# Kernel optimization log

Measured on AMD Instinct MI355X. Metric: run time of the kernel, lower is better.

The kernel has to match this reference:

```python
"""Hybrid interleaved autoregressive decoder trunk: DEPTH post-norm (DeepNorm) layers.

Layer i uses token mixer (i mod 4): 0 differential attention, 1 forgetting attention (FoX),
2 multi-head latent attention (MLA, decoupled rotary key), 3 MoBA block-sparse attention.
Every layer is followed by a gated MLP with a causal depthwise width-3 convolution on the gate branch.
Residual update: x <- LayerNorm(alpha * x + sublayer(x)), alpha = (2*DEPTH)^(1/4).

Inputs:  x (BATCH, SEQ, D_MODEL) float32, positions (BATCH, SEQ) int32, per-mixer weights stacked
         over the layers that use that mixer, FFN / LayerNorm weights stacked over DEPTH.
Output:  (BATCH, SEQ, D_MODEL).
"""
import math
import jax, jax.numpy as jnp
from jax import lax

D_MODEL = 1024
BATCH = 2
SEQ = 8192
DEPTH = 4

N_MIXERS = 4
ROPE_THETA = 500000.0
Q_BLOCK = 128
LN_EPS = 1e-5
RMS_EPS = 1e-6
MAX_POS_OFFSET = 4096
DIFF_HEADS = 8
DIFF_HEAD_DIM = 64
FOX_HEADS = 16
FOX_HEAD_DIM = 64
MLA_HEADS = 16
MLA_NOPE = 64
MLA_ROPE = 32
MLA_V = 64
MLA_Q_RANK = 384
MLA_KV_RANK = 256
MOBA_HEADS = 16
MOBA_HEAD_DIM = 64
MOBA_BLOCK = 256
MOBA_TOPK = 3
MOBA_Q_CHUNK = 32
PARTIAL_ROT = 64 // 4
D_FF = 2816
CONV_WIDTH = 3
DEEPNORM_ALPHA = (2 * DEPTH) ** 0.25
DEEPNORM_BETA = (8 * DEPTH) ** -0.25


def _n_uses(m):
    return len(range(m, DEPTH, N_MIXERS))


def diff_lambda_init(layer):
    return 0.8 - 0.6 * math.exp(-0.3 * layer)


def layer_norm(x, g, b):
    xf = x.astype(jnp.float32)
    mu = xf.mean(-1, keepdims=True)
    var = jnp.square(xf - mu).mean(-1, keepdims=True)
    y = (xf - mu) * lax.rsqrt(var + LN_EPS) * g.astype(jnp.float32) + b.astype(jnp.float32)
    return y.astype(x.dtype)


def rms_norm(x, g):
    xf = x.astype(jnp.float32)
    y = xf * lax.rsqrt(jnp.mean(xf * xf, -1, keepdims=True) + RMS_EPS) * g.astype(jnp.float32)
    return y.astype(x.dtype)


def rotary_angles(positions, rot_dim):
    inv_freq = ROPE_THETA ** (-jnp.arange(0, rot_dim, 2, dtype=jnp.float32) / rot_dim)
    ang = positions.astype(jnp.float32)[..., None] * inv_freq
    return jnp.cos(ang), jnp.sin(ang)


def apply_rotary(x, cos, sin, rot_dim):
    expand = (1,) * (x.ndim - 3)
    cos = cos.reshape(cos.shape[:2] + expand + cos.shape[-1:])
    sin = sin.reshape(sin.shape[:2] + expand + sin.shape[-1:])
    half = rot_dim // 2
    xr = x[..., :rot_dim].astype(jnp.float32)
    x1, x2 = xr[..., :half], xr[..., half:]
    rot = jnp.concatenate([x1 * cos - x2 * sin, x2 * cos + x1 * sin], -1).astype(x.dtype)
    return jnp.concatenate([rot, x[..., rot_dim:]], -1)


def causal_mask(q_start, q_len, k_len):
    q_idx = q_start + jnp.arange(q_len)
    k_idx = jnp.arange(k_len)
    return k_idx[None, :] <= q_idx[:, None]


def masked_softmax(scores, mask):
    s = jnp.where(mask, scores.astype(jnp.float32), -jnp.inf)
    return jax.nn.softmax(s, axis=-1)


def sweep_query_blocks(block_fn, seq, block):
    starts = jnp.arange(seq // block) * block
    out = lax.map(block_fn, starts)
    n, b, blk, f = out.shape
    return out.transpose(1, 0, 2, 3).reshape(b, n * blk, f)


def diff_attention(x, cos, sin, w_qkv, lam_q1, lam_k1, lam_q2, lam_k2, subln_g, w_o, lambda_init):
    B, S, _ = x.shape
    H, d = DIFF_HEADS, DIFF_HEAD_DIM
    q, k, v = jnp.split(x @ w_qkv, 3, axis=-1)
    q = apply_rotary(q.reshape(B, S, H, 2, d), cos, sin, PARTIAL_ROT).transpose(0, 2, 3, 1, 4)
    k = apply_rotary(k.reshape(B, S, H, 2, d), cos, sin, PARTIAL_ROT).transpose(0, 2, 3, 1, 4)
    v = v.reshape(B, S, H, 2 * d).transpose(0, 2, 1, 3)
    f32 = jnp.float32
    lam = (jnp.exp(jnp.sum(lam_q1.astype(f32) * lam_k1.astype(f32)))
           - jnp.exp(jnp.sum(lam_q2.astype(f32) * lam_k2.astype(f32))) + lambda_init)
    scale = d ** -0.5

    def block(start):
        qb = lax.dynamic_slice_in_dim(q, start, Q_BLOCK, axis=3)
        s = jnp.einsum('bhcqd,bhckd->bhcqk', qb, k) * scale
        p = masked_softmax(s, causal_mask(start, Q_BLOCK, S))
        a = (p[:, :, 0] - lam * p[:, :, 1]).astype(v.dtype)
        o = jnp.einsum('bhqk,bhkd->bqhd', a, v)
        o = rms_norm(o, subln_g) * (1.0 - lambda_init)
        return o.reshape(B, Q_BLOCK, H * 2 * d)

    return sweep_query_blocks(block, S, Q_BLOCK) @ w_o


def forgetting_attention(x, w_in, b_f, w_o):
    B, S, _ = x.shape
    H, d = FOX_HEADS, FOX_HEAD_DIM
    q, k, v, f_logit = jnp.split(x @ w_in, [H * d, 2 * H * d, 3 * H * d], axis=-1)
    q = q.reshape(B, S, H, d).transpose(0, 2, 1, 3)
    k = k.reshape(B, S, H, d).transpose(0, 2, 1, 3)
    v = v.reshape(B, S, H, d).transpose(0, 2, 1, 3)
    log_f = jax.nn.log_sigmoid((f_logit + b_f).astype(jnp.float32))
    c = jnp.cumsum(log_f, axis=1).transpose(0, 2, 1)
    scale = d ** -0.5

    def block(start):
        qb = lax.dynamic_slice_in_dim(q, start, Q_BLOCK, axis=2)
        cb = lax.dynamic_slice_in_dim(c, start, Q_BLOCK, axis=2)
        s = (jnp.einsum('bhqd,bhkd->bhqk', qb, k).astype(jnp.float32) * scale
             + cb[..., :, None] - c[..., None, :])
        p = masked_softmax(s, causal_mask(start, Q_BLOCK, S)).astype(v.dtype)
        o = jnp.einsum('bhqk,bhkd->bqhd', p, v)
        return o.reshape(B, Q_BLOCK, H * d)

    return sweep_query_blocks(block, S, Q_BLOCK) @ w_o


def latent_attention(x, cos, sin, w_down, q_norm_g, kv_norm_g, w_uq, w_ukv, w_o):
    B, S, _ = x.shape
    H = MLA_HEADS
    c_q, c_kv, k_rope = jnp.split(x @ w_down, [MLA_Q_RANK, MLA_Q_RANK + MLA_KV_RANK], axis=-1)
    c_q = rms_norm(c_q, q_norm_g)
    c_kv = rms_norm(c_kv, kv_norm_g)
    q = (c_q @ w_uq).reshape(B, S, H, MLA_NOPE + MLA_ROPE)
    q_nope = q[..., :MLA_NOPE].transpose(0, 2, 1, 3)
    q_rope = apply_rotary(q[..., MLA_NOPE:], cos, sin, MLA_ROPE).transpose(0, 2, 1, 3)
    kv = (c_kv @ w_ukv).reshape(B, S, H, MLA_NOPE + MLA_V)
    k_nope = kv[..., :MLA_NOPE].transpose(0, 2, 1, 3)
    v = kv[..., MLA_NOPE:].transpose(0, 2, 1, 3)
    k_rope = apply_rotary(k_rope, cos, sin, MLA_ROPE)
    scale = (MLA_NOPE + MLA_ROPE) ** -0.5

    def block(start):
        qn = lax.dynamic_slice_in_dim(q_nope, start, Q_BLOCK, axis=2)
        qr = lax.dynamic_slice_in_dim(q_rope, start, Q_BLOCK, axis=2)
        s = (jnp.einsum('bhqd,bhkd->bhqk', qn, k_nope)
             + jnp.einsum('bhqr,bkr->bhqk', qr, k_rope)) * scale
        p = masked_softmax(s, causal_mask(start, Q_BLOCK, S)).astype(v.dtype)
        o = jnp.einsum('bhqk,bhkd->bqhd', p, v)
        return o.reshape(B, Q_BLOCK, H * MLA_V)

    return sweep_query_blocks(block, S, Q_BLOCK) @ w_o


def moba_attention(x, cos, sin, w_qkv, w_o):
    B, S, _ = x.shape
    H, d, BS, QC = MOBA_HEADS, MOBA_HEAD_DIM, MOBA_BLOCK, MOBA_Q_CHUNK
    q, k, v = jnp.split(x @ w_qkv, 3, axis=-1)
    q = apply_rotary(q.reshape(B, S, H, d), cos, sin, PARTIAL_ROT).transpose(0, 2, 1, 3)
    k = apply_rotary(k.reshape(B, S, H, d), cos, sin, PARTIAL_ROT).transpose(0, 2, 1, 3)
    v = v.reshape(B, S, H, d).transpose(0, 2, 1, 3)
    nb = -(-S // BS)
    pad = nb * BS - S
    k_blocks = jnp.pad(k, ((0, 0), (0, 0), (0, pad), (0, 0))).reshape(B, H, nb, BS, d)
    v_blocks = jnp.pad(v, ((0, 0), (0, 0), (0, pad), (0, 0))).reshape(B, H, nb, BS, d)
    k_mean = k_blocks.astype(jnp.float32).mean(axis=3).astype(k.dtype)
    topk = min(MOBA_TOPK, max(nb - 1, 1))
    bidx = jnp.arange(B)[:, None, None, None]
    hidx = jnp.arange(H)[None, :, None, None]
    scale = d ** -0.5

    def chunk(start):
        qc = lax.dynamic_slice_in_dim(q, start, QC, axis=2)
        cur = start // BS
        gate = jnp.einsum('bhqd,bhnd->bhqn', qc, k_mean).astype(jnp.float32)
        gate = jnp.where(jnp.arange(nb) < cur, gate, -jnp.inf)
        _, idx = lax.top_k(gate, topk)
        sel_ok = idx < cur
        k_sel = k_blocks[bidx, hidx, idx]
        v_sel = v_blocks[bidx, hidx, idx]
        s_sel = jnp.einsum('bhqd,bhqnkd->bhqnk', qc, k_sel).reshape(B, H, QC, topk * BS)
        k_own = lax.dynamic_index_in_dim(k_blocks, cur, axis=2, keepdims=False)
        v_own = lax.dynamic_index_in_dim(v_blocks, cur, axis=2, keepdims=False)
        s_own = jnp.einsum('bhqd,bhkd->bhqk', qc, k_own)
        own_mask = (cur * BS + jnp.arange(BS))[None, :] <= (start + jnp.arange(QC))[:, None]
        s = jnp.concatenate([s_sel, s_own], -1) * scale
        mask = jnp.concatenate([jnp.repeat(sel_ok, BS, axis=-1),
                                jnp.broadcast_to(own_mask, (B, H, QC, BS))], -1)
        p = masked_softmax(s, mask).astype(v.dtype)
        p_sel = p[..., :topk * BS].reshape(B, H, QC, topk, BS)
        o = (jnp.einsum('bhqnk,bhqnkd->bqhd', p_sel, v_sel)
             + jnp.einsum('bhqk,bhkd->bqhd', p[..., topk * BS:], v_own))
        return o.reshape(B, QC, H * d)

    return sweep_query_blocks(chunk, S, QC) @ w_o


def conv_ffn(x, w_in, conv_w, conv_b, w_out):
    gate, up = jnp.split(x @ w_in, 2, axis=-1)
    gate = lax.conv_general_dilated(
        gate, conv_w[:, None, :], window_strides=(1,), padding=[(CONV_WIDTH - 1, 0)],
        dimension_numbers=('NWC', 'WIO', 'NWC'), feature_group_count=D_FF) + conv_b
    return (jax.nn.silu(gate) * up) @ w_out


def setup_inputs(seed: int = 0) -> dict:
    key = jax.random.key(seed)
    keys = iter(jax.random.split(key, 32))
    f32 = jnp.float32

    def normal(shape, std):
        return std * jax.random.normal(next(keys), shape, f32)

    def gain(shape):
        return 1.0 + normal(shape, 0.02)

    n_diff, n_fox, n_mla, n_moba = [_n_uses(m) for m in range(N_MIXERS)]
    D = D_MODEL
    beta = DEEPNORM_BETA
    x = normal((BATCH, SEQ, D), 1.0)
    offset = jax.random.randint(next(keys), (BATCH, 1), 0, MAX_POS_OFFSET, dtype=jnp.int32)
    positions = jnp.arange(SEQ, dtype=jnp.int32)[None, :] + offset
    diff_w = DIFF_HEADS * 2 * DIFF_HEAD_DIM
    fox_w = FOX_HEADS * FOX_HEAD_DIM
    moba_w = MOBA_HEADS * MOBA_HEAD_DIM
    return {
        'x': x,
        'positions': positions,
        'diff_w_qkv': normal((n_diff, D, 3 * diff_w), D ** -0.5),
        'diff_lambda_q1': normal((n_diff, DIFF_HEAD_DIM), 0.1),
        'diff_lambda_k1': normal((n_diff, DIFF_HEAD_DIM), 0.1),
        'diff_lambda_q2': normal((n_diff, DIFF_HEAD_DIM), 0.1),
        'diff_lambda_k2': normal((n_diff, DIFF_HEAD_DIM), 0.1),
        'diff_subln_g': gain((n_diff, 2 * DIFF_HEAD_DIM)),
        'diff_w_o': normal((n_diff, diff_w, D), beta * diff_w ** -0.5),
        'fox_w_in': normal((n_fox, D, 3 * fox_w + FOX_HEADS), D ** -0.5),
        'fox_b_f': jax.random.uniform(next(keys), (n_fox, FOX_HEADS), f32, 1.0, 5.0),
        'fox_w_o': normal((n_fox, fox_w, D), beta * fox_w ** -0.5),
        'mla_w_down': normal((n_mla, D, MLA_Q_RANK + MLA_KV_RANK + MLA_ROPE), D ** -0.5),
        'mla_q_norm_g': gain((n_mla, MLA_Q_RANK)),
        'mla_kv_norm_g': gain((n_mla, MLA_KV_RANK)),
        'mla_w_uq': normal((n_mla, MLA_Q_RANK, MLA_HEADS * (MLA_NOPE + MLA_ROPE)), MLA_Q_RANK ** -0.5),
        'mla_w_ukv': normal((n_mla, MLA_KV_RANK, MLA_HEADS * (MLA_NOPE + MLA_V)), MLA_KV_RANK ** -0.5),
        'mla_w_o': normal((n_mla, MLA_HEADS * MLA_V, D), beta * (MLA_HEADS * MLA_V) ** -0.5),
        'moba_w_qkv': normal((n_moba, D, 3 * moba_w), D ** -0.5),
        'moba_w_o': normal((n_moba, moba_w, D), beta * moba_w ** -0.5),
        'ffn_w_in': normal((DEPTH, D, 2 * D_FF), D ** -0.5),
        'ffn_conv_w': normal((DEPTH, CONV_WIDTH, D_FF), CONV_WIDTH ** -0.5),
        'ffn_conv_b': normal((DEPTH, D_FF), 0.02),
        'ffn_w_out': normal((DEPTH, D_FF, D), beta * D_FF ** -0.5),
        'ln1_g': gain((DEPTH, D)),
        'ln1_b': normal((DEPTH, D), 0.02),
        'ln2_g': gain((DEPTH, D)),
        'ln2_b': normal((DEPTH, D), 0.02),
    }


def reference(x, positions, diff_w_qkv, diff_lambda_q1, diff_lambda_k1, diff_lambda_q2, diff_lambda_k2,
              diff_subln_g, diff_w_o, fox_w_in, fox_b_f, fox_w_o, mla_w_down, mla_q_norm_g, mla_kv_norm_g,
              mla_w_uq, mla_w_ukv, mla_w_o, moba_w_qkv, moba_w_o, ffn_w_in, ffn_conv_w, ffn_conv_b,
              ffn_w_out, ln1_g, ln1_b, ln2_g, ln2_b):
    cos_p, sin_p = rotary_angles(positions, PARTIAL_ROT)
    cos_m, sin_m = rotary_angles(positions, MLA_ROPE)
    h = x
    for i in range(DEPTH):
        m, u = i % N_MIXERS, i // N_MIXERS
        if m == 0:
            y = diff_attention(h, cos_p, sin_p, diff_w_qkv[u], diff_lambda_q1[u], diff_lambda_k1[u],
                               diff_lambda_q2[u], diff_lambda_k2[u], diff_subln_g[u], diff_w_o[u],
                               diff_lambda_init(i))
        elif m == 1:
            y = forgetting_attention(h, fox_w_in[u], fox_b_f[u], fox_w_o[u])
        elif m == 2:
            y = latent_attention(h, cos_m, sin_m, mla_w_down[u], mla_q_norm_g[u], mla_kv_norm_g[u],
                                 mla_w_uq[u], mla_w_ukv[u], mla_w_o[u])
        else:
            y = moba_attention(h, cos_p, sin_p, moba_w_qkv[u], moba_w_o[u])
        h = layer_norm(DEEPNORM_ALPHA * h + y, ln1_g[i], ln1_b[i])
        f = conv_ffn(h, ffn_w_in[i], ffn_conv_w[i], ffn_conv_b[i], ffn_w_out[i])
        h = layer_norm(DEEPNORM_ALPHA * h + f, ln2_g[i], ln2_b[i])
    return h
```

## Files before the change

### kernel.hip

```cpp
#include <hip/hip_runtime.h>
#include <hip/hip_cooperative_groups.h>
#include <cstdio>
#include <cstdint>
namespace cg = cooperative_groups;
namespace pg8 {
#define PG8_LAS __attribute__((address_space(3)))
typedef unsigned short bf16_t;
typedef short bf16x8 __attribute__((ext_vector_type(8)));
typedef float f32x4 __attribute__((ext_vector_type(4)));
typedef unsigned u32x4 __attribute__((ext_vector_type(4)));
constexpr int BM = 256, BK = 64, HALF = 128, HTB = HALF * BK * 2  , STAGE_BYTES = 8 * HTB, NXCD = 8, WGM = 8;

__host__ __device__ __forceinline__ int lds_byte(int r, int c) { const int st = (r >> 4) * 2 + (c >> 5), rr = r & 15, cc = c & 31, ob = rr * 64 + cc * 2; return st * 1024 + (ob ^ (((ob >> 9) & 1) << 5)); }
__host__ __device__ __forceinline__ void stage_rc(int b, int& R, int& C) { const int st = b / 1024, sb = b % 1024, swz = sb ^ (((sb >> 9) & 1) << 5); R = (st >> 1) * 16 + swz / 64; C = (st & 1) * 32 + (swz % 64) / 2; }
__host__ __device__ __forceinline__ int perm32(int rho) { const int n = rho >> 4, i = rho & 15; return 8 * (i >> 2) + 4 * n + (i & 3); }

struct Unit { int pm, pn; };
struct Gemm { const bf16_t* A; const bf16_t* Bt; int M, N, K; int amode;
    __device__ __forceinline__ size_t arow(int pm) const { return amode ? (size_t)(254 * pm - 190 * (pm / 33)) : (size_t)pm * 256; } };

struct StaticOrder {
    int nM, nN, nwg, G, c;
    __host__ __device__ void init(int M, int N, int G_, int c_) { nM = M / BM; nN = N / BM; nwg = nM * nN; G = G_; c = c_; }
    __host__ __device__ bool next(int i, Unit& u) const {
        const long L = (long)i * G + c; if (L >= nwg) return false;
        int wgid = (int)L; { const int q = nwg / NXCD, r = nwg % NXCD, xcd = wgid % NXCD, off = wgid / NXCD; wgid = (xcd < r ? xcd * (q + 1) : r * (q + 1) + (xcd - r) * q) + off; }
        const int nig = WGM * nN, gid = wgid / nig, fm = gid * WGM, gsz = (nM - fm) < WGM ? (nM - fm) : WGM;
        u.pm = fm + ((wgid % nig) % gsz); u.pn = (wgid % nig) / gsz; return true;
    }
    __device__ __forceinline__ void a_ready(const Unit&) const {}
    __device__ __forceinline__ void done(const Unit&) const {}
};
__device__ __forceinline__ unsigned cvt_pk_bf16(float lo, float hi) { unsigned r; asm volatile("v_cvt_pk_bf16_f32 %0, %1, %2" : "=v"(r) : "v"(lo), "v"(hi)); return r; }
typedef float f32x2 __attribute__((ext_vector_type(2)));
template <class Epi, class Sched, bool ALIGN_EPI = false, bool SP2 = false>
__device__ __forceinline__ void gemm_phase(PG8_LAS unsigned char* lds, const Gemm g, const Sched& S, const Epi& E) {
    int tid_o = threadIdx.x; asm volatile("" : "+v"(tid_o)); const int tid = tid_o, wid = __builtin_amdgcn_readfirstlane(tid >> 6), lane = tid & 63, wr = wid >> 2, wc = wid & 3, fr = lane & 15, fq = lane >> 4;
    const int K = g.K, nt = K / BK;
    unsigned voffA[2], voffB[2];
#pragma unroll
    for (int i = 0; i < 2; ++i) { int R, C; stage_rc(tid * 16 + i * 8192, R, C); const int Rb = Epi::PERM ? ((R & ~31) + perm32(R & 31)) : R;
        voffA[i] = (unsigned)(R * K + C) * 2u; voffB[i] = (unsigned)(Rb * K + C) * 2u; }
    const size_t kstep = (size_t)(BK * 2);
    const size_t hstep = (size_t)HALF * K * 2;
    const size_t tstep = 2 * hstep;
    const unsigned ldsw = (unsigned)wid * 1024u;
    const int aoff = lds_byte(wr * 64 + fr, fq * 8), boff = lds_byte(wc * 32 + fr, fq * 8);
#define PG8_SA(b, h) (((b) * 2 + (h)) * HTB)
#define PG8_SB(b, h) ((4 + (b) * 2 + (h)) * HTB)
#define PG8_STAGE(bufoff, gbase, voff) do { _Pragma("unroll") for (int _i = 0; _i < 2; ++_i) \
        __builtin_amdgcn_global_load_lds((const unsigned*)((const char*)(gbase) + (voff)[_i]), (PG8_LAS unsigned*)(lds + (bufoff) + ldsw + _i * 8192), 16, 0, 0); } while (0)
#define PG8_LDA(dst, b, h) do { _Pragma("unroll") for (int m = 0; m < 4; ++m) _Pragma("unroll") for (int k = 0; k < 2; ++k) dst[m][k] = *(const PG8_LAS bf16x8*)(lds + PG8_SA(b, h) + aoff + m * 2048 + k * 1024); } while (0)
#define PG8_LDB(dst, b, h) do { _Pragma("unroll") for (int n = 0; n < 2; ++n) _Pragma("unroll") for (int k = 0; k < 2; ++k) dst[n][k] = *(const PG8_LAS bf16x8*)(lds + PG8_SB(b, h) + boff + n * 2048 + k * 1024); } while (0)
#define PG8_MMA(ai, bj, At, Bt) do { __builtin_amdgcn_s_setprio(1); _Pragma("unroll") for (int m = 0; m < 4; ++m) _Pragma("unroll") for (int n = 0; n < 2; ++n) _Pragma("unroll") for (int k = 0; k < 2; ++k) \
        acc[ai][bj][m][n] = __builtin_amdgcn_mfma_f32_16x16x32_bf16(Bt[n][k], At[m][k], acc[ai][bj][m][n], 0, 0, 0); __builtin_amdgcn_s_setprio(0); } while (0)
#define PG8_WAIT_V(n) asm volatile("s_waitcnt vmcnt(" #n ")" ::: "memory")
#define PG8_WAIT_L(n) asm volatile("s_waitcnt lgkmcnt(" #n ")" ::: "memory")
#define PG8_BAR __builtin_amdgcn_s_barrier()
#define PG8_SCHED __builtin_amdgcn_sched_barrier(0)
    Unit cur, nxt; int ui = 0;
    if (!S.next(0, cur)) return;
    f32x4 acc[2][2][4][2];
#pragma unroll
    for (int a = 0; a < 2; ++a)
#pragma unroll
        for (int b = 0; b < 2; ++b)
#pragma unroll
            for (int m = 0; m < 4; ++m)
#pragma unroll
                for (int n = 0; n < 2; ++n) acc[a][b][m][n] = (f32x4){0.f, 0.f, 0.f, 0.f};
    bf16x8 At[4][2], B0[2][2], B1[2][2];
    const char* cA = (const char*)g.A + g.arow(cur.pm) * (size_t)K * 2; const char* cB = (const char*)g.Bt + (size_t)cur.pn * tstep;
    S.a_ready(cur);
    if constexpr (SP2) {
        PG8_STAGE(PG8_SB(0, 0), cB, voffB); PG8_STAGE(PG8_SB(0, 1), cB + hstep, voffB); PG8_STAGE(PG8_SA(0, 0), cA, voffA); PG8_STAGE(PG8_SA(0, 1), cA + hstep, voffA);
        if (wr == 1) PG8_BAR;
        PG8_WAIT_V(2); PG8_BAR;
        PG8_STAGE(PG8_SB(1, 0), cB + kstep, voffB); PG8_STAGE(PG8_SA(1, 0), cA + kstep, voffA); PG8_STAGE(PG8_SB(1, 1), cB + hstep + kstep, voffB);
        PG8_WAIT_V(6); PG8_BAR;
    } else {
        PG8_STAGE(PG8_SB(0, 0), cB, voffB); PG8_STAGE(PG8_SA(0, 0), cA, voffA); PG8_STAGE(PG8_SB(0, 1), cB + hstep, voffB); PG8_STAGE(PG8_SA(0, 1), cA + hstep, voffA);
        if (wr == 1) PG8_BAR;
        PG8_WAIT_V(4); PG8_BAR;
        PG8_STAGE(PG8_SB(1, 0), cB + kstep, voffB); PG8_STAGE(PG8_SA(1, 0), cA + kstep, voffA); PG8_STAGE(PG8_SB(1, 1), cB + hstep + kstep, voffB);
        PG8_WAIT_V(6); PG8_BAR;
    }
    for (;;) {
        const bool has_next = S.next(ui + 1, nxt);
        const char* nA = has_next ? (const char*)g.A + g.arow(nxt.pm) * (size_t)K * 2 : cA; const char* nB = has_next ? (const char*)g.Bt + (size_t)nxt.pn * tstep : cB;
        for (int t = 0; t < nt; t += 2) {
            const bool last = (t == nt - 2);
            const char* a1 = cA + (size_t)(t + 1) * kstep;
            const char* a2 = last ? nA : cA + (size_t)(t + 2) * kstep; const char* b2 = last ? nB : cB + (size_t)(t + 2) * kstep;
            const char* a3 = a2 + kstep; const char* b3 = b2 + kstep;
            if (last && has_next) S.a_ready(nxt);
            if constexpr (SP2) {
            PG8_LDB(B0, 0, 0); PG8_LDB(B1, 0, 1); PG8_SCHED; PG8_LDA(At, 0, 0); PG8_STAGE(PG8_SA(1, 1), a1 + hstep, voffA);
            PG8_WAIT_V(8); PG8_WAIT_L(0); PG8_BAR; PG8_MMA(0, 0, At, B0); PG8_MMA(0, 1, At, B1); PG8_BAR; PG8_SCHED;
            PG8_LDA(At, 0, 1); PG8_STAGE(PG8_SB(0, 0), b2, voffB); PG8_STAGE(PG8_SB(0, 1), b2 + hstep, voffB); PG8_STAGE(PG8_SA(0, 0), a2, voffA);
            PG8_WAIT_V(8); PG8_WAIT_L(0); PG8_BAR; PG8_MMA(1, 0, At, B0); PG8_MMA(1, 1, At, B1); PG8_BAR; PG8_SCHED;
            PG8_LDB(B0, 1, 0); PG8_LDB(B1, 1, 1); PG8_SCHED; PG8_LDA(At, 1, 0); PG8_STAGE(PG8_SA(0, 1), a2 + hstep, voffA);
            PG8_WAIT_V(8); PG8_WAIT_L(0); PG8_BAR; PG8_MMA(0, 0, At, B0); PG8_MMA(0, 1, At, B1); PG8_BAR; PG8_SCHED;
            PG8_LDA(At, 1, 1); PG8_STAGE(PG8_SB(1, 0), b3, voffB); PG8_STAGE(PG8_SB(1, 1), b3 + hstep, voffB); PG8_STAGE(PG8_SA(1, 0), a3, voffA);
            PG8_WAIT_V(8); PG8_WAIT_L(0); PG8_BAR; PG8_MMA(1, 0, At, B0); PG8_MMA(1, 1, At, B1); PG8_BAR; PG8_SCHED;
            } else {
            PG8_LDB(B0, 0, 0); PG8_SCHED; PG8_LDA(At, 0, 0); PG8_STAGE(PG8_SA(1, 1), a1 + hstep, voffA);
            PG8_WAIT_L(8); PG8_BAR; PG8_WAIT_L(0); PG8_MMA(0, 0, At, B0); PG8_BAR; PG8_SCHED;
            PG8_LDB(B1, 0, 1); PG8_STAGE(PG8_SB(0, 0), b2, voffB);
            PG8_BAR; PG8_WAIT_L(0); PG8_MMA(0, 1, At, B1); PG8_BAR;
            PG8_LDA(At, 0, 1); PG8_STAGE(PG8_SA(0, 0), a2, voffA);
            PG8_BAR; PG8_WAIT_L(0); PG8_MMA(1, 0, At, B0); PG8_BAR; PG8_SCHED;
            PG8_STAGE(PG8_SB(0, 1), b2 + hstep, voffB);
            PG8_WAIT_V(6); PG8_BAR; PG8_MMA(1, 1, At, B1); PG8_BAR;
            PG8_LDB(B0, 1, 0); PG8_SCHED; PG8_LDA(At, 1, 0); PG8_STAGE(PG8_SA(0, 1), a2 + hstep, voffA);
            PG8_WAIT_L(8); PG8_BAR; PG8_WAIT_L(0); PG8_MMA(0, 0, At, B0); PG8_BAR; PG8_SCHED;
            PG8_LDB(B1, 1, 1); PG8_STAGE(PG8_SB(1, 0), b3, voffB);
            PG8_BAR; PG8_WAIT_L(0); PG8_MMA(0, 1, At, B1); PG8_BAR;
            PG8_LDA(At, 1, 1); PG8_STAGE(PG8_SA(1, 0), a3, voffA);
            PG8_BAR; PG8_WAIT_L(0); PG8_MMA(1, 0, At, B0); PG8_BAR; PG8_SCHED;
            PG8_STAGE(PG8_SB(1, 1), b3 + hstep, voffB);
            PG8_WAIT_V(6); PG8_BAR; PG8_MMA(1, 1, At, B1); PG8_BAR;
            }
        }
        if constexpr (ALIGN_EPI) { if (wr == 0) PG8_BAR; }
        if constexpr (!Epi::AFTER_DRAIN) { E(acc, cur, wr, wc, fr, fq); S.done(cur); }
        if (!has_next) break;
#pragma unroll
        for (int a = 0; a < 2; ++a)
#pragma unroll
            for (int b = 0; b < 2; ++b)
#pragma unroll
                for (int m = 0; m < 4; ++m)
#pragma unroll
                    for (int n = 0; n < 2; ++n) acc[a][b][m][n] = (f32x4){0.f, 0.f, 0.f, 0.f};
        cur = nxt; cA = nA; cB = nB; ++ui;
        if constexpr (ALIGN_EPI) { if (wr == 1) PG8_BAR; }
    }
    PG8_WAIT_V(0);
    if constexpr (!ALIGN_EPI) { if (wr == 0) PG8_BAR; }
    PG8_BAR;
    if constexpr (Epi::AFTER_DRAIN) { E.fused(acc, cur, wr, wc, fr, fq, lds, wid, lane); S.done(cur); }
#undef PG8_SA
#undef PG8_SB
#undef PG8_STAGE
#undef PG8_LDA
#undef PG8_LDB
#undef PG8_MMA
#undef PG8_WAIT_V
#undef PG8_WAIT_L
#undef PG8_BAR
#undef PG8_SCHED
}
}

constexpr int BATCH = 2, SEQ = 8192, DM = 1024, T = BATCH * SEQ, DFF = 2816;
constexpr float LN_EPS = 1e-5f, RMS_EPS = 1e-6f;
constexpr float ALPHA = 1.681792830507429f;
constexpr float LOG2E = 1.4426950408889634f;
#define LAS __attribute__((address_space(3)))
typedef unsigned short bf16_t;
typedef pg8::f32x4 f32x4;
typedef pg8::u32x4 u32x4;
typedef short bf16x8 __attribute__((ext_vector_type(8)));
typedef short s16x4 __attribute__((ext_vector_type(4)));
typedef float f32x16 __attribute__((ext_vector_type(16)));
typedef float f32x2_t __attribute__((ext_vector_type(2)));
typedef __bf16 bf16x2_t __attribute__((ext_vector_type(2)));
typedef unsigned u32x2 __attribute__((ext_vector_type(2)));

constexpr size_t MiB = 1u << 20;
constexpr size_t WS_CSP = 0;
constexpr size_t WS_CSM = 1 * MiB;
constexpr size_t WS_LOGF = 3 * MiB;
constexpr size_t WS_KM = 4 * MiB;
constexpr size_t WS_WT = 5 * MiB;
constexpr size_t WT_MIXA = WS_WT, WT_MIXB = WS_WT + 7 * MiB, WT_MIXC = WS_WT + 8 * MiB + 512 * 1024, WT_WO = WS_WT + 9 * MiB + 512 * 1024;
constexpr size_t WT_FIN = WS_WT + 11 * MiB + 512 * 1024, WT_FOUT = WS_WT + 22 * MiB + 512 * 1024;
constexpr size_t WS_HB = 33 * MiB + 8192;
constexpr size_t WS_ACT0 = 66 * MiB;
constexpr size_t WS_Q = WS_ACT0, WS_K = WS_ACT0 + 32 * MiB, WS_V = WS_ACT0 + 64 * MiB, WS_OC = WS_ACT0 + 96 * MiB, WS_AO = WS_ACT0 + 96 * MiB;
constexpr size_t WS_MQ = WS_ACT0, WS_MK = WS_ACT0 + 48 * MiB, WS_MV = WS_ACT0 + 96 * MiB, WS_MAO = WS_ACT0 + 128 * MiB, WS_CQ = WS_ACT0 + 160 * MiB, WS_CKV = WS_ACT0 + 172 * MiB;
constexpr size_t WS_FACT = WS_ACT0;
constexpr size_t WS_END = 256 * MiB;
static_assert(WS_CKV + (size_t)T * 256 * 2 <= WS_END && WS_OC + (size_t)2 * T * 1024 * 2 <= WS_END, "ws map");

constexpr int RING_BYTES = 131072, LDS_XB = RING_BYTES + 1024, LDS_BYTES = 147456;
constexpr int ATT_EXTRA = 98304;

struct Params { const void* in[28]; float* out; unsigned char* ws; };

__device__ __forceinline__ unsigned pk2(float lo, float hi) { f32x2_t v = {lo, hi}; bf16x2_t b = __builtin_convertvector(v, bf16x2_t); return __builtin_bit_cast(unsigned, b); }
__device__ __forceinline__ float bf2f(unsigned short h) { return __builtin_bit_cast(float, (unsigned)h << 16); }
__device__ __forceinline__ float bflo(unsigned w) { return __builtin_bit_cast(float, w << 16); }
__device__ __forceinline__ float bfhi(unsigned w) { return __builtin_bit_cast(float, w & 0xffff0000u); }
__device__ __forceinline__ float wave_sum(float v) {
#pragma unroll
    for (int o = 1; o < 64; o <<= 1) v += __shfl_xor(v, o);
    return v;
}
#define LDS_WAIT() asm volatile("s_waitcnt lgkmcnt(0)" ::: "memory")

namespace pg8 {
enum { EM_PLAIN = 0, EM_QKV_ROT = 1, EM_MLA_Q = 2, EM_MLA_KV = 3, EM_FOX = 4, EM_GU = 5 };
template <int MODE> struct EpiB {
    static constexpr bool PERM = true, AFTER_DRAIN = false;
    bf16_t* O0; long ostride; int ld; const float* cs; float* logf; const float* bf;
    __device__ __forceinline__ void operator()(const f32x4 (&acc)[2][2][4][2], const Unit& u, int wr, int wc, int fr, int fq) const {
        const int row0 = u.pm * BM + wr * 64 + fr;
        if (MODE == EM_FOX && u.pn == 12) {
            if (wc == 0 && fq < 2) {
#pragma unroll
                for (int ai = 0; ai < 2; ++ai)
#pragma unroll
                    for (int m = 0; m < 4; ++m) { const int row = row0 + ai * HALF + m * 16;
#pragma unroll
                        for (int n = 0; n < 2; ++n) { f32x4 o;
#pragma unroll
                            for (int e = 0; e < 4; ++e) { const float x = acc[ai][0][m][n][e] + bf[8 * fq + 4 * n + e];
                                o[e] = (x >= 0.f) ? -__logf(1.f + __expf(-x)) : (x - __logf(1.f + __expf(x))); }
                            *(f32x4*)(logf + (size_t)row * 16 + 8 * fq + 4 * n) = o; } }
            }
            return;
        }
#pragma unroll
        for (int bj = 0; bj < 2; ++bj) {
            const int cbase = u.pn * BM + bj * HALF + wc * 32;
            bf16_t* dst; int cc, ldd = ld; bool rotp = false, rotm = false;
            if (MODE == EM_PLAIN || MODE == EM_QKV_ROT || MODE == EM_FOX) { const int t = cbase >> 10; dst = O0 + (long)t * ostride; cc = cbase - (t << 10) + 8 * fq; rotp = (MODE == EM_QKV_ROT) && t < 2 && ((cbase & 63) == 0); }
            else if (MODE == EM_MLA_Q) { dst = O0; cc = cbase + 8 * fq; rotm = ((cbase >> 5) % 3) == 2; }
            else if (MODE == EM_MLA_KV) { const int h = cbase >> 7, j = cbase & 127; if (j < 64) { dst = O0; cc = 96 * h + j + 8 * fq; ldd = 1536; } else { dst = O0 + ostride; cc = 64 * h + (j - 64) + 8 * fq; ldd = 1024; } }
            else { dst = O0; cc = cbase + 8 * fq; }
#pragma unroll
            for (int ai = 0; ai < 2; ++ai)
#pragma unroll
                for (int m = 0; m < 4; ++m) {
                    const int row = row0 + ai * HALF + m * 16;
                    f32x4 v0 = acc[ai][bj][m][0], v1 = acc[ai][bj][m][1];
                    if (rotp) {
                        f32x4 o0, o1;
#pragma unroll
                        for (int e = 0; e < 4; ++e) { o0[e] = __shfl_xor(v0[e], 16); o1[e] = __shfl_xor(v1[e], 16); }
                        const f32x4 c0 = *(const f32x4*)(cs + (size_t)row * 16), c1 = *(const f32x4*)(cs + (size_t)row * 16 + 4), s0 = *(const f32x4*)(cs + (size_t)row * 16 + 8), s1 = *(const f32x4*)(cs + (size_t)row * 16 + 12);
                        const float sg = (fq == 0) ? -1.f : 1.f;
                        if (fq < 2) { v0 = v0 * c0 + sg * (o0 * s0); v1 = v1 * c1 + sg * (o1 * s1); }
                    }
                    if (rotm) {
                        f32x4 o0, o1;
#pragma unroll
                        for (int e = 0; e < 4; ++e) { o0[e] = __shfl_xor(v0[e], 32); o1[e] = __shfl_xor(v1[e], 32); }
                        const int f0 = 8 * (fq & 1);
                        const f32x4 c0 = *(const f32x4*)(cs + (size_t)row * 32 + f0), c1 = *(const f32x4*)(cs + (size_t)row * 32 + f0 + 4), s0 = *(const f32x4*)(cs + (size_t)row * 32 + 16 + f0), s1 = *(const f32x4*)(cs + (size_t)row * 32 + 16 + f0 + 4);
                        const float sg = (fq < 2) ? -1.f : 1.f;
                        v0 = v0 * c0 + sg * (o0 * s0); v1 = v1 * c1 + sg * (o1 * s1);
                    }
                    u32x4 w; w.x = pk2(v0[0], v0[1]); w.y = pk2(v0[2], v0[3]); w.z = pk2(v1[0], v1[1]); w.w = pk2(v1[2], v1[3]);
                    *(u32x4*)(dst + (size_t)row * ldd + cc) = w;
                    asm volatile("" ::: "memory");
                }
        }
    }
};
struct EpiF {
    static constexpr bool PERM = false, AFTER_DRAIN = false;
    const float* base; float* out; int ldc; float alpha;
    __device__ __forceinline__ void operator()(const f32x4 (&acc)[2][2][4][2], const Unit& u, int wr, int wc, int fr, int fq) const {
        const int row0 = u.pm * BM + wr * 64 + fr, col0 = u.pn * BM + wc * 32 + 4 * fq;
#pragma unroll
        for (int ai = 0; ai < 2; ++ai)
#pragma unroll
            for (int m = 0; m < 4; ++m) { const size_t off = (size_t)(row0 + ai * HALF + m * 16) * ldc + col0;
#pragma unroll
                for (int bj = 0; bj < 2; ++bj)
#pragma unroll
                    for (int n = 0; n < 2; ++n) { f32x4 v = acc[ai][bj][m][n]; if (base) v = v + alpha * *(const f32x4*)(base + off + bj * HALF + n * 16); *(f32x4*)(out + off + bj * HALF + n * 16) = v; }
                asm volatile("" ::: "memory"); }
    }
};
struct EpiConv {
    static constexpr bool PERM = true, AFTER_DRAIN = false;
    bf16_t* act; const float* cw; const float* cb; PG8_LAS float* xb;
    __device__ __forceinline__ void operator()(const f32x4 (&acc)[2][2][4][2], const Unit& u, int wr, int wc, int fr, int fq) const {
        const int lane = 16 * fq + fr;
        if (fr >= 14) {
#pragma unroll
            for (int ai = 0; ai < 2; ++ai)
#pragma unroll
                for (int n = 0; n < 2; ++n) *(PG8_LAS f32x4*)(xb + ((2 * ai + wr) * 2 + (fr - 14)) * 128 + 32 * wc + 8 * fq + 4 * n) = acc[ai][0][3][n];
        }
        asm volatile("s_waitcnt lgkmcnt(0)\n\ts_barrier" ::: "memory");
        const int b = u.pm / 33, i = u.pm % 33, tl0 = 254 * i - 2;
        const int fcol = u.pn * 128 + 32 * wc + 8 * fq;
        f32x4 w0[2], w1[2], w2[2], bb[2];
#pragma unroll
        for (int n = 0; n < 2; ++n) { w0[n] = *(const f32x4*)(cw + fcol + 4 * n); w1[n] = *(const f32x4*)(cw + DFF + fcol + 4 * n); w2[n] = *(const f32x4*)(cw + 2 * DFF + fcol + 4 * n); bb[n] = *(const f32x4*)(cb + fcol + 4 * n); }
#pragma unroll
        for (int ai = 0; ai < 2; ++ai)
#pragma unroll
            for (int m = 0; m < 4; ++m) {
                const int lr = ai * HALF + wr * 64 + m * 16 + fr, tl = tl0 + lr;
                const int G = 2 * ai + wr;
                u32x4 w;
#pragma unroll
                for (int n = 0; n < 2; ++n) {
                    const f32x4 g0 = acc[ai][0][m][n];
                    f32x4 a1, a2, b1, b2;
#pragma unroll
                    for (int e = 0; e < 4; ++e) { a1[e] = __shfl(g0[e], (lane + 63) & 63); a2[e] = __shfl(g0[e], (lane + 62) & 63); }
                    if (m > 0) {
#pragma unroll
                        for (int e = 0; e < 4; ++e) { const float pv = acc[ai][0][m > 0 ? m - 1 : 0][n][e]; b1[e] = __shfl(pv, (lane + 15) & 63); b2[e] = __shfl(pv, (lane + 14) & 63); }
                    } else if (G > 0) {
                        b1 = *(const PG8_LAS f32x4*)(xb + ((G - 1) * 2 + 1) * 128 + 32 * wc + 8 * fq + 4 * n);
                        b2 = *(const PG8_LAS f32x4*)(xb + ((G - 1) * 2 + (fr & 1)) * 128 + 32 * wc + 8 * fq + 4 * n);
                    } else { b1 = (f32x4){0.f, 0.f, 0.f, 0.f}; b2 = b1; }
                    f32x4 g1 = (fr >= 1) ? a1 : b1, g2 = (fr >= 2) ? a2 : b2;
                    if (tl < 1) g1 = (f32x4){0.f, 0.f, 0.f, 0.f};
                    if (tl < 2) g2 = (f32x4){0.f, 0.f, 0.f, 0.f};
                    const f32x4 cv = w2[n] * g0 + w1[n] * g1 + w0[n] * g2 + bb[n];
                    const f32x4 up = acc[ai][1][m][n];
                    f32x4 r;
#pragma unroll
                    for (int e = 0; e < 4; ++e) r[e] = cv[e] * __builtin_amdgcn_rcpf(1.f + __expf(-cv[e])) * up[e];
                    if (n == 0) { w.x = pk2(r[0], r[1]); w.y = pk2(r[2], r[3]); } else { w.z = pk2(r[0], r[1]); w.w = pk2(r[2], r[3]); }
                }
                if (lr >= 2 && tl < SEQ) *(u32x4*)(act + (size_t)(b * SEQ + tl) * DFF + fcol) = w;
                asm volatile("" ::: "memory");
            }
    }
};
}

namespace att {
__device__ __forceinline__ int crow(int r, int hi) { return (r & 3) + 8 * (r >> 2) + 4 * hi; }
typedef short v4i16_t __attribute__((ext_vector_type(4)));
__device__ __forceinline__ s16x4 vtr(const LAS unsigned char* p) { return __builtin_bit_cast(s16x4, __builtin_amdgcn_ds_read_tr16_b64_v4i16((LAS v4i16_t*)p)); }
__device__ __forceinline__ bf16x8 pack8(const f32x16& p, int b) {
    u32x4 w; w.x = pk2(p[b], p[b + 1]); w.y = pk2(p[b + 2], p[b + 3]); w.z = pk2(p[b + 4], p[b + 5]); w.w = pk2(p[b + 6], p[b + 7]);
    return __builtin_bit_cast(bf16x8, w);
}
template <int DQK, int DV, int MODE>
__device__ __forceinline__ void attn_unit(const bf16_t* Qh, int qp, const bf16_t* Kh, int kp, const bf16_t* Vh, int vp, bf16_t* Oh, int op, int qb, float sc,
                                          LAS unsigned char* lds, const LAS float* kbias, const LAS float* kmean) {
    constexpr int NQ = DQK / 16, NO = DV / 32, KBYTES = 64 * DQK * 2, VBYTES = 64 * DV * 2, NKP = DQK / 8, NVP = DV / 8;
    constexpr int NKR = (NKP + 7) / 8, NVR = NVP / 8;
    constexpr int OFF_K = 0, OFF_V = 2 * KBYTES, OFF_WS = OFF_V + 2 * VBYTES, OFF_OST = OFF_WS + 2048;
    static_assert(OFF_OST + 8 * 64 * DV <= (MODE == 0 ? RING_BYTES : ATT_EXTRA), "attention LDS map");
    int tid_o = threadIdx.x; asm volatile("" : "+v"(tid_o));
    const int tid = tid_o, lane = tid & 63, r32 = lane & 31, hi = lane >> 5;
    const int wid = __builtin_amdgcn_readfirstlane(tid >> 6);
    LAS float* wsf = (LAS float*)(lds + OFF_WS) + wid * 64;
    const int q0 = 256 * qb, qrel = 32 * wid + r32;
    const bf16_t* Qw = Qh + (size_t)(q0 + qrel) * qp;
    bf16x8 qr[NQ];
#pragma unroll
    for (int d0 = 0; d0 < NQ; ++d0) qr[d0] = *(const bf16x8*)(Qw + 16 * d0 + 8 * hi);
    unsigned selbits = 0u;
    if (MODE == 2) {
        float v0 = -INFINITY, v1 = -INFINITY, v2 = -INFINITY; int i0 = -1, i1 = -1, i2 = -1;
        for (int n = 0; n < qb; ++n) {
            float g = 0.f;
#pragma unroll
            for (int d0 = 0; d0 < NQ; ++d0)
#pragma unroll
                for (int e = 0; e < 8; ++e) g += bf2f((unsigned short)qr[d0][e]) * kmean[n * 64 + 16 * d0 + 8 * hi + e];
            g += __shfl_xor(g, 32);
            if (g > v0) { v2 = v1; i2 = i1; v1 = v0; i1 = i0; v0 = g; i0 = n; }
            else if (g > v1) { v2 = v1; i2 = i1; v1 = g; i1 = n; }
            else if (g > v2) { v2 = g; i2 = n; }
        }
        if (i0 >= 0) selbits |= 1u << i0;
        if (i1 >= 0) selbits |= 1u << i1;
        if (i2 >= 0) selbits |= 1u << i2;
    }
    float kbref = 0.f;
    if (MODE == 1) kbref = kbias[q0];
    float m_run = -1e30f, l_run = 0.f;
    f32x16 o[NO];
#pragma unroll
    for (int d0 = 0; d0 < NO; ++d0) o[d0] = f32x16{};
    const int NT = 4 * qb + 4;
    u32x4 kreg[NKR], vreg[NVR];
#define ATT_LOAD(j) do { \
    _Pragma("unroll") for (int i_ = 0; i_ < NKR; ++i_) { const int c_ = wid + 8 * i_; if (c_ < NKP) kreg[i_] = *(const u32x4*)(Kh + (size_t)(64 * (j) + lane) * kp + 8 * c_); } \
    _Pragma("unroll") for (int i_ = 0; i_ < NVR; ++i_) { const int p_ = wid + 8 * i_; const int row_ = 16 * (p_ & 3) + (lane >> 2), col_ = 32 * (p_ >> 2) + 8 * (lane & 3); \
        vreg[i_] = *(const u32x4*)(Vh + (size_t)(64 * (j) + row_) * vp + col_); } } while (0)
#define ATT_STORE(buf) do { \
    _Pragma("unroll") for (int i_ = 0; i_ < NKR; ++i_) { const int c_ = wid + 8 * i_; if (c_ < NKP) *(LAS u32x4*)(lds + OFF_K + (buf) * KBYTES + c_ * 1024 + lane * 16) = kreg[i_]; } \
    _Pragma("unroll") for (int i_ = 0; i_ < NVR; ++i_) { const int p_ = wid + 8 * i_; *(LAS u32x4*)(lds + OFF_V + (buf) * VBYTES + p_ * 1024 + lane * 16) = vreg[i_]; } } while (0)
    ATT_LOAD(0); ATT_STORE(0);
    __syncthreads();
    for (int j = 0; j < NT; ++j) {
        if (j + 1 < NT) ATT_LOAD(j + 1);
        const int jb = j - (NT - 4);
        bool active = true, need = true;
        if (jb >= 0 && 64 * jb > 32 * wid + 31) active = false;
        if (MODE == 2 && jb < 0) { need = ((selbits >> (j >> 2)) & 1u) != 0u; if (!__any(need)) active = false; }
        if (active) {
            const LAS unsigned char* Kb = lds + OFF_K + (j & 1) * KBYTES;
            const LAS unsigned char* Vb = lds + OFF_V + (j & 1) * VBYTES;
            f32x16 p0 = f32x16{}, p1 = f32x16{};
#pragma unroll
            for (int d0 = 0; d0 < NQ; ++d0) {
                const bf16x8 a0 = *(const LAS bf16x8*)(Kb + (2 * d0 + hi) * 1024 + r32 * 16);
                const bf16x8 a1 = *(const LAS bf16x8*)(Kb + (2 * d0 + hi) * 1024 + r32 * 16 + 512);
                p0 = __builtin_amdgcn_mfma_f32_32x32x16_bf16(a0, qr[d0], p0, 0, 0, 0);
                p1 = __builtin_amdgcn_mfma_f32_32x32x16_bf16(a1, qr[d0], p1, 0, 0, 0);
            }
            if (MODE == 1) {
#pragma unroll
                for (int g = 0; g < 4; ++g) {
                    const f32x4 b0 = *(const LAS f32x4*)(kbias + 64 * j + 4 * hi + 8 * g), b1 = *(const LAS f32x4*)(kbias + 64 * j + 32 + 4 * hi + 8 * g);
#pragma unroll
                    for (int e = 0; e < 4; ++e) { p0[4 * g + e] = p0[4 * g + e] * sc + (b0[e] - kbref); p1[4 * g + e] = p1[4 * g + e] * sc + (b1[e] - kbref); }
                }
            } else {
#pragma unroll
                for (int r = 0; r < 16; ++r) { p0[r] *= sc; p1[r] *= sc; }
            }
            if (jb >= 0) {
#pragma unroll
                for (int r = 0; r < 16; ++r) { const int kv = 64 * jb + crow(r, hi); if (kv > qrel) p0[r] = -INFINITY; if (kv + 32 > qrel) p1[r] = -INFINITY; }
            }
            if (MODE == 2 && jb < 0) {
                if (!need) {
#pragma unroll
                    for (int r = 0; r < 16; ++r) { p0[r] = -INFINITY; p1[r] = -INFINITY; }
                }
            }
            float mx = fmaxf(p0[0], p1[0]);
#pragma unroll
            for (int r = 1; r < 16; ++r) mx = fmaxf(mx, fmaxf(p0[r], p1[r]));
            mx = fmaxf(mx, __shfl_xor(mx, 32));
            const float m_new = fmaxf(m_run, mx);
            const float alpha = __builtin_amdgcn_exp2f(m_run - m_new);
            m_run = m_new;
            float ls = 0.f;
#pragma unroll
            for (int r = 0; r < 16; ++r) { p0[r] = __builtin_amdgcn_exp2f(p0[r] - m_new); p1[r] = __builtin_amdgcn_exp2f(p1[r] - m_new); ls += p0[r] + p1[r]; }
            l_run = l_run * alpha + ls;
            if (!__all(alpha == 1.0f)) {
                if (hi == 0) wsf[r32] = alpha;
#pragma unroll
                for (int r = 0; r < 16; ++r) { const float a = wsf[crow(r, hi)];
#pragma unroll
                    for (int d0 = 0; d0 < NO; ++d0) o[d0][r] *= a; }
            }
            bf16x8 pa[4];
            pa[0] = pack8(p0, 0); pa[1] = pack8(p0, 8); pa[2] = pack8(p1, 0); pa[3] = pack8(p1, 8);
            const LAS unsigned char* vpb = Vb + ((lane >> 4) & 1) * 32 + (lane & 3) * 8 + (4 * hi + ((lane & 15) >> 2)) * 64;
#pragma unroll
            for (int d0 = 0; d0 < NO; ++d0)
#pragma unroll
                for (int ks = 0; ks < 4; ++ks) {
                    const s16x4 lo = vtr(vpb + d0 * 4096 + ks * 1024), hh = vtr(vpb + d0 * 4096 + ks * 1024 + 512);
                    const bf16x8 bfr = (bf16x8){lo[0], lo[1], lo[2], lo[3], hh[0], hh[1], hh[2], hh[3]};
                    o[d0] = __builtin_amdgcn_mfma_f32_32x32x16_bf16(pa[ks], bfr, o[d0], 0, 0, 0);
                }
        }
        if (j + 1 < NT) ATT_STORE((j + 1) & 1);
        __syncthreads();
    }
#undef ATT_LOAD
#undef ATT_STORE
    const float lt = l_run + __shfl_xor(l_run, 32);
    if (hi == 0) wsf[32 + r32] = 1.0f / lt;
    LAS bf16_t* stg = (LAS bf16_t*)(lds + OFF_OST) + wid * 32 * DV;
#pragma unroll
    for (int r = 0; r < 16; ++r) { const int orow = crow(r, hi); const float rl = wsf[32 + orow];
#pragma unroll
        for (int d0 = 0; d0 < NO; ++d0) stg[orow * DV + d0 * 32 + r32] = (bf16_t)(pk2(o[d0][r] * rl, 0.f) & 0xffffu); }
    LDS_WAIT();
    bf16_t* Ow = Oh + (size_t)(q0 + 32 * wid) * op;
#pragma unroll
    for (int i = 0; i < DV / 16; ++i) { const int idx = i * 64 + lane, row = idx / (DV / 8), ch = idx % (DV / 8);
        const u32x4 v = *(const LAS u32x4*)(stg + row * DV + ch * 8); *(u32x4*)(Ow + (size_t)row * op + ch * 8) = v; }
    LDS_WAIT();
}
}

__device__ __forceinline__ void tr_item(const float* W, int ldw, bf16_t* WT, int K, int k0, int n0, int drow0, LAS float* scr, int lane) {
#pragma unroll 8
    for (int i = 0; i < 32; ++i) { const int kk = 2 * i + (lane >> 5); scr[kk * 33 + (lane & 31)] = W[(size_t)(k0 + kk) * ldw + n0 + (lane & 31)]; }
    LDS_WAIT(); asm volatile("" ::: "memory");
    const int c = lane & 7;
#pragma unroll
    for (int j = 0; j < 4; ++j) { const int n = (lane >> 3) + 8 * j; const LAS float* s = scr + (8 * c) * 33 + n;
        u32x4 o; o.x = pk2(s[0 * 33], s[1 * 33]); o.y = pk2(s[2 * 33], s[3 * 33]); o.z = pk2(s[4 * 33], s[5 * 33]); o.w = pk2(s[6 * 33], s[7 * 33]);
        *(u32x4*)(WT + (size_t)(drow0 + n) * K + k0 + 8 * c) = o; }
    LDS_WAIT(); asm volatile("" ::: "memory");
}
__device__ __forceinline__ int ffn_perm(int n0) { return n0 < DFF ? (n0 >> 7) * 256 + (n0 & 127) : ((n0 - DFF) >> 7) * 256 + 128 + ((n0 - DFF) & 127); }
#define TRJ(Wp, LDW, KK, NC, WTp, PERMF) { const int ni_ = ((KK) / 64) * ((NC) / 32); if (r >= 0 && r < ni_) { const int nblk_ = (NC) / 32, kb_ = r / nblk_, nb_ = r % nblk_; \
    jW = (Wp); jld = (LDW); jK = (KK); jk0 = 64 * kb_; jn0 = 32 * nb_; jdr = (PERMF) ? ffn_perm(jn0) : jn0; jWT = (WTp); r = -1; } else if (r >= 0) r -= ni_; }

__device__ __forceinline__ void convert_weights(const Params& P, int layer, LAS unsigned char* lds, int gw, int NGW, int wid, int lane, int gtid, int GT) {
    LAS float* scr = (LAS float*)(lds + wid * 16384);
    unsigned char* ws = P.ws;
    const float* fin = (const float*)P.in[20] + (size_t)layer * DM * 2 * DFF;
    const float* fout = (const float*)P.in[23] + (size_t)layer * DFF * DM;
    bf16_t* wfin = (bf16_t*)(ws + WT_FIN); bf16_t* wfout = (bf16_t*)(ws + WT_FOUT);
    bf16_t* wa = (bf16_t*)(ws + WT_MIXA); bf16_t* wb = (bf16_t*)(ws + WT_MIXB); bf16_t* wc = (bf16_t*)(ws + WT_MIXC); bf16_t* wo = (bf16_t*)(ws + WT_WO);
    constexpr int NI_F = 16 * 176 + 44 * 32;
    const int nmix = (layer == 2) ? (16 * 21 + 6 * 48 + 4 * 64 + 512) : (1536 + 512);
    for (int it = gw; it < NI_F + nmix; it += NGW) {
        int r = it;
        const float* jW = nullptr; bf16_t* jWT = nullptr; int jld = 0, jK = 0, jk0 = 0, jn0 = 0, jdr = 0;
        TRJ(fin, 2 * DFF, DM, 2 * DFF, wfin, 1)
        TRJ(fout, DM, DFF, DM, wfout, 0)
        if (layer == 0) { TRJ((const float*)P.in[2], 3072, 1024, 3072, wa, 0) TRJ((const float*)P.in[8], 1024, 1024, 1024, wo, 0) }
        else if (layer == 1) { TRJ((const float*)P.in[9], 3088, 1024, 3072, wa, 0) TRJ((const float*)P.in[11], 1024, 1024, 1024, wo, 0) }
        else if (layer == 2) { TRJ((const float*)P.in[12], 672, 1024, 672, wa, 0) TRJ((const float*)P.in[15], 1536, 384, 1536, wb, 0) TRJ((const float*)P.in[16], 2048, 256, 2048, wc, 0) TRJ((const float*)P.in[17], 1024, 1024, 1024, wo, 0) }
        else { TRJ((const float*)P.in[18], 3072, 1024, 3072, wa, 0) TRJ((const float*)P.in[19], 1024, 1024, 1024, wo, 0) }
        if (jW) tr_item(jW, jld, jWT, jK, jk0, jn0, jdr, scr, lane);
    }
    if (layer == 1) {
        const float* w = (const float*)P.in[9];
        for (int e = gtid; e < 256 * 1024; e += GT) { const int n = e >> 10, k = e & 1023; const float v = (n < 16) ? w[(size_t)k * 3088 + 3072 + n] : 0.f; wa[(size_t)(3072 + n) * 1024 + k] = (bf16_t)(pk2(v, 0.f) & 0xffffu); }
    }
    if (layer == 2) {
        for (int e = gtid; e < 96 * 1024 / 8; e += GT) *(u32x4*)(wa + (size_t)672 * 1024 + (size_t)e * 8) = (u32x4){0u, 0u, 0u, 0u};
    }
}

__device__ __forceinline__ void sincos_d(double a, float& s, float& c) {
    const double k = rint(a * 0.63661977236758134308);
    double r = fma(-k, 1.57079632679489655800, a); r = fma(-k, 6.12323399573676603587e-17, r);
    const int q = (int)((long long)k & 3);
    const double r2 = r * r;
    const double sp = r * (1.0 + r2 * (-1.0 / 6 + r2 * (1.0 / 120 + r2 * (-1.0 / 5040 + r2 * (1.0 / 362880 + r2 * (-1.0 / 39916800 + r2 * (1.0 / 6227020800.0)))))));
    const double cp = 1.0 + r2 * (-0.5 + r2 * (1.0 / 24 + r2 * (-1.0 / 720 + r2 * (1.0 / 40320 + r2 * (-1.0 / 3628800 + r2 * (1.0 / 479001600 + r2 * (-1.0 / 87178291200.0)))))));
    const double ss = (q == 0) ? sp : (q == 1) ? cp : (q == 2) ? -sp : -cp;
    const double cc = (q == 0) ? cp : (q == 1) ? -sp : (q == 2) ? -cp : sp;
    s = (float)ss; c = (float)cc;
}
__device__ __forceinline__ double inv_freq_p(int i) {
    const double t[8] = {1.0, 0.19392274474868576, 0.03760603093086393, 0.007292664737217109, 0.001414213562373095, 0.0002742481756762073, 5.318295896944988e-05, 1.031338537721246e-05};
    double v = t[0];
#pragma unroll
    for (int j = 1; j < 8; ++j) v = (i == j) ? t[j] : v;
    return v;
}
__device__ __forceinline__ double inv_freq_m(int i) {
    const double t[16] = {1.0, 0.44036660267178046, 0.19392274474868576, 0.08539710028576561, 0.03760603093086393, 0.016560440080994446, 0.007292664737217109, 0.003211445994752591,
                          0.001414213562373095, 0.000622772421914596, 0.0002742481756762073, 0.00012076973741146504, 5.318295896944988e-05, 2.341999896140934e-05, 1.031338537721246e-05, 4.5416704806078695e-06};
    double v = t[0];
#pragma unroll
    for (int j = 1; j < 16; ++j) v = (i == j) ? t[j] : v;
    return v;
}

__device__ __forceinline__ void ln_row(const float* zrow, float* hrow, bf16_t* brow, const float* g, const float* b, int lane) {
    f32x4 v[4]; float s = 0.f;
#pragma unroll
    for (int j = 0; j < 4; ++j) { v[j] = *(const f32x4*)(zrow + 4 * lane + 256 * j); s += (v[j][0] + v[j][1]) + (v[j][2] + v[j][3]); }
    const float mean = wave_sum(s) * (1.f / DM); float s2 = 0.f;
#pragma unroll
    for (int j = 0; j < 4; ++j) { v[j] = v[j] - mean; s2 += (v[j][0] * v[j][0] + v[j][1] * v[j][1]) + (v[j][2] * v[j][2] + v[j][3] * v[j][3]); }
    const float rstd = 1.f / sqrtf(wave_sum(s2) * (1.f / DM) + LN_EPS);
#pragma unroll
    for (int j = 0; j < 4; ++j) { const f32x4 gg = *(const f32x4*)(g + 4 * lane + 256 * j), bb = *(const f32x4*)(b + 4 * lane + 256 * j);
        const f32x4 y = v[j] * rstd * gg + bb; *(f32x4*)(hrow + 4 * lane + 256 * j) = y;
        u32x2 w; w.x = pk2(y[0], y[1]); w.y = pk2(y[2], y[3]); *(u32x2*)(brow + 4 * lane + 256 * j) = w; }
}

template <int DQK, int DV, int MODE>
__device__ __forceinline__ void attn_phase(const bf16_t* Qh, int qp, const bf16_t* Kh, int kp, const bf16_t* Vh, int vp, bf16_t* Oh, int op, float sc, LAS unsigned char* lds, int s) {
    const LAS float* ex = (const LAS float*)(lds + ATT_EXTRA);
    for (int i = 0; i < 4; ++i) { const int qb = (i == 0) ? s : (i == 1) ? 15 - s : (i == 2) ? 16 + s : 31 - s;
#ifndef SKIP_ATT
        att::attn_unit<DQK, DV, MODE>(Qh, qp, Kh, kp, Vh, vp, Oh, op, qb, sc, lds, ex, ex);
#endif
    }
}

#define GEMM_PHASE(EPI_T, EPI, Aptr, Bptr, Mv, Nv, Kv, AMODE) do { int kv_ = (Kv); asm volatile("" : "+s"(kv_)); pg8::Gemm g_{(Aptr), (Bptr), (Mv), (Nv), kv_, (AMODE)}; pg8::StaticOrder S_; S_.init((Mv), (Nv), G, bx); \
    pg8::gemm_phase<EPI_T, pg8::StaticOrder, true, true>(lds, g_, S_, (EPI)); } while (0)

__global__ void __launch_bounds__(512, 2) mega_fwd(Params P) {
    extern __shared__ __attribute__((aligned(16))) unsigned char lds_raw[];
    LAS unsigned char* lds = (LAS unsigned char*)lds_raw;
    cg::grid_group grid = cg::this_grid();
    const int G = gridDim.x, bx = blockIdx.x;
    const int vcu = (bx % 8) * (G / 8) + bx / 8;
    const int NGW = G * 8, GT = G * 512;
#define IDS int tid = threadIdx.x; asm volatile("" : "+v"(tid)); const int lane = tid & 63, wid = __builtin_amdgcn_readfirstlane(tid >> 6), gw = bx * 8 + wid, gtid = bx * 512 + tid; (void)lane; (void)gw; (void)gtid;
    unsigned char* ws = P.ws;
    float* hf = P.out;
    const float* x = (const float*)P.in[0];
    const int* pos = (const int*)P.in[1];
    bf16_t* HB = (bf16_t*)(ws + WS_HB);
    float* CSP = (float*)(ws + WS_CSP); float* CSM = (float*)(ws + WS_CSM); float* LOGF = (float*)(ws + WS_LOGF); float* KM = (float*)(ws + WS_KM);
    bf16_t* WA = (bf16_t*)(ws + WT_MIXA); bf16_t* WB = (bf16_t*)(ws + WT_MIXB); bf16_t* WC = (bf16_t*)(ws + WT_MIXC); bf16_t* WO = (bf16_t*)(ws + WT_WO);
    bf16_t* WFIN = (bf16_t*)(ws + WT_FIN); bf16_t* WFOUT = (bf16_t*)(ws + WT_FOUT);
    bf16_t* FACT = (bf16_t*)(ws + WS_FACT);
    const int abh = vcu >> 3, as = vcu & 7, ab = abh >> 4, ahh = abh & 15;

    { IDS
    for (int e = gtid; e < T * 8; e += GT) { const int row = e >> 3, i = e & 7; float s, c; sincos_d((double)pos[row] * inv_freq_p(i), s, c); CSP[row * 16 + i] = c; CSP[row * 16 + 8 + i] = s; }
    for (int e = gtid; e < T * 16; e += GT) { const int row = e >> 4, i = e & 15; float s, c; sincos_d((double)pos[row] * inv_freq_m(i), s, c); CSM[row * 32 + i] = c; CSM[row * 32 + 16 + i] = s; }
    for (int e = gtid; e < T * DM / 8; e += GT) { const f32x4 a = *(const f32x4*)(x + (size_t)e * 8), b = *(const f32x4*)(x + (size_t)e * 8 + 4);
        u32x4 w; w.x = pk2(a[0], a[1]); w.y = pk2(a[2], a[3]); w.z = pk2(b[0], b[1]); w.w = pk2(b[2], b[3]); *(u32x4*)(HB + (size_t)e * 8) = w; }
    convert_weights(P, 0, lds, gw, NGW, wid, lane, gtid, GT); }
    grid.sync();

    for (int layer = 0; layer < 4; ++layer) {
        const float* hbase = (layer == 0) ? x : hf;
        const bf16_t* AO = nullptr;
        if (layer == 0) {
#ifndef SKIP_R1
            bf16_t* Q = (bf16_t*)(ws + WS_Q); bf16_t* K = (bf16_t*)(ws + WS_K); bf16_t* V = (bf16_t*)(ws + WS_V); bf16_t* OC = (bf16_t*)(ws + WS_OC);
            { pg8::EpiB<pg8::EM_QKV_ROT> E{Q, (long)(K - Q), 1024, CSP, nullptr, nullptr}; GEMM_PHASE(pg8::EpiB<pg8::EM_QKV_ROT>, E, HB, WA, T, 3072, 1024, 0); }
            grid.sync();
            { const size_t rb = (size_t)ab * SEQ * 1024;
              attn_phase<64, 128, 0>(Q + rb + ahh * 64, 1024, K + rb + ahh * 64, 1024, V + rb + (ahh >> 1) * 128, 1024, OC + (size_t)(ahh & 1) * T * 1024 + rb + (ahh >> 1) * 128, 1024, 0.125f * LOG2E, lds, as); }
            grid.sync();
            { IDS const float* lq1 = (const float*)P.in[3]; const float* lk1 = (const float*)P.in[4]; const float* lq2 = (const float*)P.in[5]; const float* lk2 = (const float*)P.in[6]; const float* sg = (const float*)P.in[7];
              const float d1 = wave_sum(lq1[lane] * lk1[lane]), d2 = wave_sum(lq2[lane] * lk2[lane]);
              const float lam = expf(d1) - expf(d2) + 0.2f;
              float gl[16];
#pragma unroll
              for (int e = 0; e < 16; ++e) gl[e] = sg[(lane & 7) * 16 + e] * 0.8f;
              bf16_t* AOw = Q;
              for (int row = gw; row < T; row += NGW) {
                  const u32x4* p1 = (const u32x4*)(OC + (size_t)row * 1024 + 16 * lane); const u32x4* p2 = (const u32x4*)(OC + (size_t)T * 1024 + (size_t)row * 1024 + 16 * lane);
                  const u32x4 a0 = p1[0], a1 = p1[1], b0 = p2[0], b1 = p2[1];
                  float v[16];
#pragma unroll
                  for (int e = 0; e < 4; ++e) { v[2 * e] = bflo(a0[e]) - lam * bflo(b0[e]); v[2 * e + 1] = bfhi(a0[e]) - lam * bfhi(b0[e]); v[8 + 2 * e] = bflo(a1[e]) - lam * bflo(b1[e]); v[8 + 2 * e + 1] = bfhi(a1[e]) - lam * bfhi(b1[e]); }
                  float ss = 0.f;
#pragma unroll
                  for (int e = 0; e < 16; ++e) ss += v[e] * v[e];
                  ss += __shfl_xor(ss, 1); ss += __shfl_xor(ss, 2); ss += __shfl_xor(ss, 4);
                  const float rr = 1.0f / sqrtf(ss * (1.f / 128.f) + RMS_EPS);
                  u32x4 w0, w1;
#pragma unroll
                  for (int e = 0; e < 4; ++e) { w0[e] = pk2(v[2 * e] * rr * gl[2 * e], v[2 * e + 1] * rr * gl[2 * e + 1]); w1[e] = pk2(v[8 + 2 * e] * rr * gl[8 + 2 * e], v[9 + 2 * e] * rr * gl[9 + 2 * e]); }
                  u32x4* po = (u32x4*)(AOw + (size_t)row * 1024 + 16 * lane); po[0] = w0; po[1] = w1;
              }
              AO = AOw; }
            grid.sync();
#endif
        } else if (layer == 1) {
#ifndef SKIP_R2
            bf16_t* Q = (bf16_t*)(ws + WS_Q); bf16_t* K = (bf16_t*)(ws + WS_K); bf16_t* V = (bf16_t*)(ws + WS_V); bf16_t* O = (bf16_t*)(ws + WS_AO);
            { pg8::EpiB<pg8::EM_FOX> E{Q, (long)(K - Q), 1024, nullptr, LOGF, (const float*)P.in[10]}; GEMM_PHASE(pg8::EpiB<pg8::EM_FOX>, E, HB, WA, T, 3328, 1024, 0); }
            grid.sync();
            { IDS
              LAS float* kb = (LAS float*)(lds + ATT_EXTRA); LAS float* wt = (LAS float*)(lds + LDS_XB);
              float loc[16]; float run = 0.f;
#pragma unroll
              for (int e = 0; e < 16; ++e) { run += LOGF[((size_t)ab * SEQ + 16 * tid + e) * 16 + ahh]; loc[e] = run; }
              float incl = run;
#pragma unroll
              for (int off = 1; off < 64; off <<= 1) { const float t = __shfl_up(incl, off); if (lane >= off) incl += t; }
              if (lane == 63) wt[wid] = incl;
              __syncthreads();
              float basev = 0.f;
              for (int w = 0; w < wid; ++w) basev += wt[w];
              const float excl = basev + incl - run;
#pragma unroll
              for (int e = 0; e < 16; ++e) kb[16 * tid + e] = -(excl + loc[e]) * LOG2E;
              __syncthreads();
              const size_t rb = (size_t)ab * SEQ * 1024;
              attn_phase<64, 64, 1>(Q + rb + ahh * 64, 1024, K + rb + ahh * 64, 1024, V + rb + ahh * 64, 1024, O + rb + ahh * 64, 1024, 0.125f * LOG2E, lds, as); }
            AO = O;
            grid.sync();
#endif
        } else if (layer == 2) {
#ifndef SKIP_R3
            float* CD = (float*)(ws + WS_MQ); bf16_t* Q = (bf16_t*)(ws + WS_MQ); bf16_t* K = (bf16_t*)(ws + WS_MK); bf16_t* V = (bf16_t*)(ws + WS_MV); bf16_t* O = (bf16_t*)(ws + WS_MAO);
            bf16_t* CQ = (bf16_t*)(ws + WS_CQ); bf16_t* CKV = (bf16_t*)(ws + WS_CKV);
#ifndef SKIP_R3A
            { pg8::EpiF E{nullptr, CD, 768, 0.f}; GEMM_PHASE(pg8::EpiF, E, HB, WA, T, 768, 1024, 0); }
#endif
            grid.sync();
            { IDS const float* gq = (const float*)P.in[13]; const float* gk = (const float*)P.in[14];
              LAS bf16_t* rs = (LAS bf16_t*)(lds + wid * 128);
              for (int row = gw; row < T; row += NGW) {
                  const float* cd = CD + (size_t)row * 768;
                  const f32x4 a = *(const f32x4*)(cd + 4 * lane); const f32x2_t a2 = *(const f32x2_t*)(cd + 256 + 2 * lane);
                  float ss = wave_sum((a[0] * a[0] + a[1] * a[1]) + (a[2] * a[2] + a[3] * a[3]) + (a2[0] * a2[0] + a2[1] * a2[1]));
                  float rr = 1.0f / sqrtf(ss * (1.f / 384.f) + RMS_EPS);
                  { const f32x4 g4 = *(const f32x4*)(gq + 4 * lane); const f32x2_t g2 = *(const f32x2_t*)(gq + 256 + 2 * lane);
                    u32x2 w; w.x = pk2(a[0] * rr * g4[0], a[1] * rr * g4[1]); w.y = pk2(a[2] * rr * g4[2], a[3] * rr * g4[3]); *(u32x2*)(CQ + (size_t)row * 384 + 4 * lane) = w;
                    *(unsigned*)(CQ + (size_t)row * 384 + 256 + 2 * lane) = pk2(a2[0] * rr * g2[0], a2[1] * rr * g2[1]); }
                  const f32x4 c = *(const f32x4*)(cd + 384 + 4 * lane);
                  ss = wave_sum((c[0] * c[0] + c[1] * c[1]) + (c[2] * c[2] + c[3] * c[3]));
                  rr = 1.0f / sqrtf(ss * (1.f / 256.f) + RMS_EPS);
                  { const f32x4 g4 = *(const f32x4*)(gk + 4 * lane); u32x2 w; w.x = pk2(c[0] * rr * g4[0], c[1] * rr * g4[1]); w.y = pk2(c[2] * rr * g4[2], c[3] * rr * g4[3]); *(u32x2*)(CKV + (size_t)row * 256 + 4 * lane) = w; }
                  const float xr = cd[640 + (lane & 31)]; const float xo = __shfl_xor(xr, 16);
                  const float cc = CSM[(size_t)row * 32 + (lane & 15)], sn = CSM[(size_t)row * 32 + 16 + (lane & 15)];
                  const float yr = ((lane & 16) == 0) ? (xr * cc - xo * sn) : (xr * cc + xo * sn);
                  if (lane < 32) rs[lane] = (bf16_t)(pk2(yr, 0.f) & 0xffffu);
                  LDS_WAIT(); asm volatile("" ::: "memory");
                  const u32x4 kr = *(const LAS u32x4*)(rs + 8 * (lane & 3));
                  *(u32x4*)(K + (size_t)row * 1536 + 96 * (lane >> 2) + 64 + 8 * (lane & 3)) = kr;
                  LDS_WAIT(); asm volatile("" ::: "memory");
              } }
            grid.sync();
#ifndef SKIP_R3C
            { pg8::EpiB<pg8::EM_MLA_Q> E{Q, 0, 1536, CSM, nullptr, nullptr}; GEMM_PHASE(pg8::EpiB<pg8::EM_MLA_Q>, E, CQ, WB, T, 1536, 384, 0); }
#endif
#ifndef SKIP_R3D
            { pg8::EpiB<pg8::EM_MLA_KV> E{K, (long)(V - K), 1536, nullptr, nullptr, nullptr}; GEMM_PHASE(pg8::EpiB<pg8::EM_MLA_KV>, E, CKV, WC, T, 2048, 256, 0); }
#endif
            grid.sync();
            { const size_t rb = (size_t)ab * SEQ;
              attn_phase<96, 64, 0>(Q + rb * 1536 + ahh * 96, 1536, K + rb * 1536 + ahh * 96, 1536, V + rb * 1024 + ahh * 64, 1024, O + rb * 1024 + ahh * 64, 1024, 0.10206207261596575f * LOG2E, lds, as); }
            AO = O;
            grid.sync();
#endif
        } else {
#ifndef SKIP_R4
            bf16_t* Q = (bf16_t*)(ws + WS_Q); bf16_t* K = (bf16_t*)(ws + WS_K); bf16_t* V = (bf16_t*)(ws + WS_V); bf16_t* O = (bf16_t*)(ws + WS_AO);
            { pg8::EpiB<pg8::EM_QKV_ROT> E{Q, (long)(K - Q), 1024, CSP, nullptr, nullptr}; GEMM_PHASE(pg8::EpiB<pg8::EM_QKV_ROT>, E, HB, WA, T, 3072, 1024, 0); }
            grid.sync();
            { IDS for (int task = gw; task < 1024; task += NGW) {
                const int n = task & 31, bh = task >> 5, b = bh >> 4, h = bh & 15, rsub = lane >> 3, ch = lane & 7;
                float acc8[8];
#pragma unroll
                for (int e = 0; e < 8; ++e) acc8[e] = 0.f;
                const bf16_t* kp0 = K + ((size_t)b * SEQ + 256 * n + rsub) * 1024 + h * 64 + 8 * ch;
                for (int it = 0; it < 32; ++it) { const u32x4 v = *(const u32x4*)(kp0 + (size_t)it * 8 * 1024);
#pragma unroll
                    for (int e = 0; e < 4; ++e) { acc8[2 * e] += bflo(v[e]); acc8[2 * e + 1] += bfhi(v[e]); } }
#pragma unroll
                for (int e = 0; e < 8; ++e) { float t = acc8[e]; t += __shfl_xor(t, 8); t += __shfl_xor(t, 16); t += __shfl_xor(t, 32); acc8[e] = t * (1.f / 256.f); }
                if (lane < 8) { float* o = KM + (size_t)task * 64 + 8 * ch; *(f32x4*)o = (f32x4){acc8[0], acc8[1], acc8[2], acc8[3]}; *(f32x4*)(o + 4) = (f32x4){acc8[4], acc8[5], acc8[6], acc8[7]}; }
            } }
            grid.sync();
            { IDS LAS float* kml = (LAS float*)(lds + ATT_EXTRA);
              for (int e = tid; e < 32 * 64; e += 512) kml[e] = KM[(size_t)abh * 2048 + e];
              __syncthreads();
              const size_t rb = (size_t)ab * SEQ * 1024;
              attn_phase<64, 64, 2>(Q + rb + ahh * 64, 1024, K + rb + ahh * 64, 1024, V + rb + ahh * 64, 1024, O + rb + ahh * 64, 1024, 0.125f * LOG2E, lds, as); }
            AO = O;
            grid.sync();
#endif
        }
#ifndef SKIP_R5
        { pg8::EpiF E{hbase, hf, 1024, ALPHA}; GEMM_PHASE(pg8::EpiF, E, AO, WO, T, 1024, 1024, 0); }
        grid.sync();
        { IDS const float* g1 = (const float*)P.in[24] + layer * DM; const float* b1 = (const float*)P.in[25] + layer * DM;
          for (int row = gw; row < T; row += NGW) ln_row(hf + (size_t)row * DM, hf + (size_t)row * DM, HB + (size_t)row * DM, g1, b1, lane); }
        grid.sync();
#endif
#ifndef SKIP_R6
        { pg8::EpiConv E{FACT, (const float*)P.in[21] + (size_t)layer * 3 * DFF, (const float*)P.in[22] + (size_t)layer * DFF, (LAS float*)(lds + LDS_XB)};
          GEMM_PHASE(pg8::EpiConv, E, HB - 2 * 1024, WFIN, 66 * 256, 2 * DFF, 1024, 1); }
        grid.sync();
#endif
#ifndef SKIP_R7
        { pg8::EpiF E{hf, hf, 1024, ALPHA}; GEMM_PHASE(pg8::EpiF, E, FACT, WFOUT, T, 1024, DFF, 0); }
        grid.sync();
        { IDS const float* g2 = (const float*)P.in[26] + layer * DM; const float* b2 = (const float*)P.in[27] + layer * DM;
          for (int row = gw; row < T; row += NGW) ln_row(hf + (size_t)row * DM, hf + (size_t)row * DM, HB + (size_t)row * DM, g2, b2, lane);
          if (layer < 3) convert_weights(P, layer + 1, lds, gw, NGW, wid, lane, gtid, GT); }
#endif
        if (layer < 3) grid.sync();
    }
}

extern "C" void kernel_launch(void* const* d_in, const int* in_sizes, int n_in, void* d_out, int out_size, void* d_ws, size_t ws_size, hipStream_t stream) {
    static int grid = 0;
    if (grid == 0) {
        if (n_in != 28 || out_size != T * DM || ws_size < WS_END) { fprintf(stderr, "kernel_launch: unexpected shapes (n_in %d, out %d, ws %zu)\n", n_in, out_size, ws_size); grid = -1; return; }
        int dev = 0, cus = 0, per_cu = 0;
        if (hipGetDevice(&dev) != hipSuccess || hipDeviceGetAttribute(&cus, hipDeviceAttributeMultiprocessorCount, dev) != hipSuccess) { grid = -1; return; }
        if (hipFuncSetAttribute((const void*)mega_fwd, hipFuncAttributeMaxDynamicSharedMemorySize, LDS_BYTES) != hipSuccess) { fprintf(stderr, "kernel_launch: hipFuncSetAttribute failed\n"); grid = -1; return; }
        if (hipOccupancyMaxActiveBlocksPerMultiprocessor(&per_cu, (const void*)mega_fwd, 512, LDS_BYTES) != hipSuccess || per_cu < 1) fprintf(stderr, "kernel_launch: occupancy query says %d\n", per_cu);
        (void)hipGetLastError();
        grid = cus;
        if (grid != 256) { fprintf(stderr, "kernel_launch: built for 256 CUs, found %d\n", cus); grid = -1; return; }
    }
    if (grid < 0) return;
    Params p{};
    for (int i = 0; i < 28; ++i) p.in[i] = d_in[i];
    p.out = (float*)d_out; p.ws = (unsigned char*)d_ws;
    void* args[] = {&p};
    hipError_t e = hipLaunchCooperativeKernel((const void*)mega_fwd, dim3(grid), dim3(512), args, LDS_BYTES, stream);
    if (e != hipSuccess) fprintf(stderr, "cooperative launch failed: %s (grid %d)\n", hipGetErrorString(e), grid);
}
```

Baseline: 5.458 ms.

## Replace grid.sync with hierarchical XCD barrier and restructure attention softmax

Swaps cooperative-groups grid.sync for a custom two-level barrier: blocks first count in per XCD, then one representative per XCD meets at a top-level counter, which cuts contention on a single global atomic. A memset clears the barrier words before each launch, and spin loops give up after a cap or a timeout flag. Separately, the softmax scale is folded into the Q projection epilogue. The attention loop gets a lazy-max online softmax that only rescales when the running max grows past a threshold, with the negated max preloaded into the MFMA accumulator, and the FoX key bias is pre-shifted in LDS. Debug repeat macros for timing are added, and the lazy rescale threshold carries a risk of numeric overflow.

```diff
diff --git a/kernel.hip b/kernel.hip
--- a/kernel.hip
+++ b/kernel.hip
@@ -173,6 +173,7 @@
 constexpr size_t WS_CSM = 1 * MiB;
 constexpr size_t WS_LOGF = 3 * MiB;
 constexpr size_t WS_KM = 4 * MiB;
+constexpr size_t WS_CTL = 4 * MiB + 512 * 1024;
 constexpr size_t WS_WT = 5 * MiB;
 constexpr size_t WT_MIXA = WS_WT, WT_MIXB = WS_WT + 7 * MiB, WT_MIXC = WS_WT + 8 * MiB + 512 * 1024, WT_WO = WS_WT + 9 * MiB + 512 * 1024;
 constexpr size_t WT_FIN = WS_WT + 11 * MiB + 512 * 1024, WT_FOUT = WS_WT + 22 * MiB + 512 * 1024;
@@ -184,7 +185,7 @@
 constexpr size_t WS_END = 256 * MiB;
 static_assert(WS_CKV + (size_t)T * 256 * 2 <= WS_END && WS_OC + (size_t)2 * T * 1024 * 2 <= WS_END, "ws map");
 
-constexpr int RING_BYTES = 131072, LDS_XB = RING_BYTES + 1024, LDS_BYTES = 147456;
+constexpr int RING_BYTES = 131072, LDS_XB = RING_BYTES + 1024, LDS_ST = RING_BYTES + 8192, LDS_BYTES = 147456;
 constexpr int ATT_EXTRA = 98304;
 
 struct Params { const void* in[28]; float* out; unsigned char* ws; };
@@ -204,7 +205,7 @@
 enum { EM_PLAIN = 0, EM_QKV_ROT = 1, EM_MLA_Q = 2, EM_MLA_KV = 3, EM_FOX = 4, EM_GU = 5 };
 template <int MODE> struct EpiB {
     static constexpr bool PERM = true, AFTER_DRAIN = false;
-    bf16_t* O0; long ostride; int ld; const float* cs; float* logf; const float* bf;
+    bf16_t* O0; long ostride; int ld; const float* cs; float* logf; const float* bf; float qs;
     __device__ __forceinline__ void operator()(const f32x4 (&acc)[2][2][4][2], const Unit& u, int wr, int wc, int fr, int fq) const {
         const int row0 = u.pm * BM + wr * 64 + fr;
         if (MODE == EM_FOX && u.pn == 12) {
@@ -225,9 +226,9 @@
 #pragma unroll
         for (int bj = 0; bj < 2; ++bj) {
             const int cbase = u.pn * BM + bj * HALF + wc * 32;
-            bf16_t* dst; int cc, ldd = ld; bool rotp = false, rotm = false;
-            if (MODE == EM_PLAIN || MODE == EM_QKV_ROT || MODE == EM_FOX) { const int t = cbase >> 10; dst = O0 + (long)t * ostride; cc = cbase - (t << 10) + 8 * fq; rotp = (MODE == EM_QKV_ROT) && t < 2 && ((cbase & 63) == 0); }
-            else if (MODE == EM_MLA_Q) { dst = O0; cc = cbase + 8 * fq; rotm = ((cbase >> 5) % 3) == 2; }
+            bf16_t* dst; int cc, ldd = ld; bool rotp = false, rotm = false, qsc = false;
+            if (MODE == EM_PLAIN || MODE == EM_QKV_ROT || MODE == EM_FOX) { const int t = cbase >> 10; dst = O0 + (long)t * ostride; cc = cbase - (t << 10) + 8 * fq; rotp = (MODE == EM_QKV_ROT) && t < 2 && ((cbase & 63) == 0); qsc = (t == 0); }
+            else if (MODE == EM_MLA_Q) { dst = O0; cc = cbase + 8 * fq; rotm = ((cbase >> 5) % 3) == 2; qsc = true; }
             else if (MODE == EM_MLA_KV) { const int h = cbase >> 7, j = cbase & 127; if (j < 64) { dst = O0; cc = 96 * h + j + 8 * fq; ldd = 1536; } else { dst = O0 + ostride; cc = 64 * h + (j - 64) + 8 * fq; ldd = 1024; } }
             else { dst = O0; cc = cbase + 8 * fq; }
 #pragma unroll
@@ -253,6 +254,7 @@
                         const float sg = (fq < 2) ? -1.f : 1.f;
                         v0 = v0 * c0 + sg * (o0 * s0); v1 = v1 * c1 + sg * (o1 * s1);
                     }
+                    if (qsc) { v0 = v0 * qs; v1 = v1 * qs; }
                     u32x4 w; w.x = pk2(v0[0], v0[1]); w.y = pk2(v0[2], v0[3]); w.z = pk2(v1[0], v1[1]); w.w = pk2(v1[2], v1[3]);
                     *(u32x4*)(dst + (size_t)row * ldd + cc) = w;
                     asm volatile("" ::: "memory");
@@ -354,6 +356,14 @@
     bf16x8 qr[NQ];
 #pragma unroll
     for (int d0 = 0; d0 < NQ; ++d0) qr[d0] = *(const bf16x8*)(Qw + 16 * d0 + 8 * hi);
+    if (MODE == 1) {
+        LAS float* kbw = (LAS float*)kbias;
+        const float ref = kbw[q0];
+        __syncthreads();
+#pragma unroll
+        for (int e = 0; e < 4; ++e) { f32x4 t = *(LAS f32x4*)(kbw + 16 * tid + 4 * e); t = t - ref; *(LAS f32x4*)(kbw + 16 * tid + 4 * e) = t; }
+        __syncthreads();
+    }
     unsigned selbits = 0u;
     if (MODE == 2) {
         float v0 = -INFINITY, v1 = -INFINITY, v2 = -INFINITY; int i0 = -1, i1 = -1, i2 = -1;
@@ -372,9 +382,8 @@
         if (i1 >= 0) selbits |= 1u << i1;
         if (i2 >= 0) selbits |= 1u << i2;
     }
-    float kbref = 0.f;
-    if (MODE == 1) kbref = kbias[q0];
-    float m_run = -1e30f, l_run = 0.f;
+    float mhat = 0.f, l_run = 0.f; bool first = true;
+    f32x16 negm = f32x16{};
     f32x16 o[NO];
 #pragma unroll
     for (int d0 = 0; d0 < NO; ++d0) o[d0] = f32x16{};
@@ -398,24 +407,21 @@
         if (active) {
             const LAS unsigned char* Kb = lds + OFF_K + (j & 1) * KBYTES;
             const LAS unsigned char* Vb = lds + OFF_V + (j & 1) * VBYTES;
-            f32x16 p0 = f32x16{}, p1 = f32x16{};
+            f32x16 p0, p1;
 #pragma unroll
             for (int d0 = 0; d0 < NQ; ++d0) {
                 const bf16x8 a0 = *(const LAS bf16x8*)(Kb + (2 * d0 + hi) * 1024 + r32 * 16);
                 const bf16x8 a1 = *(const LAS bf16x8*)(Kb + (2 * d0 + hi) * 1024 + r32 * 16 + 512);
-                p0 = __builtin_amdgcn_mfma_f32_32x32x16_bf16(a0, qr[d0], p0, 0, 0, 0);
-                p1 = __builtin_amdgcn_mfma_f32_32x32x16_bf16(a1, qr[d0], p1, 0, 0, 0);
+                p0 = __builtin_amdgcn_mfma_f32_32x32x16_bf16(a0, qr[d0], d0 == 0 ? negm : p0, 0, 0, 0);
+                p1 = __builtin_amdgcn_mfma_f32_32x32x16_bf16(a1, qr[d0], d0 == 0 ? negm : p1, 0, 0, 0);
             }
             if (MODE == 1) {
 #pragma unroll
                 for (int g = 0; g < 4; ++g) {
                     const f32x4 b0 = *(const LAS f32x4*)(kbias + 64 * j + 4 * hi + 8 * g), b1 = *(const LAS f32x4*)(kbias + 64 * j + 32 + 4 * hi + 8 * g);
 #pragma unroll
-                    for (int e = 0; e < 4; ++e) { p0[4 * g + e] = p0[4 * g + e] * sc + (b0[e] - kbref); p1[4 * g + e] = p1[4 * g + e] * sc + (b1[e] - kbref); }
+                    for (int e = 0; e < 4; ++e) { p0[4 * g + e] += b0[e]; p1[4 * g + e] += b1[e]; }
                 }
-            } else {
-#pragma unroll
-                for (int r = 0; r < 16; ++r) { p0[r] *= sc; p1[r] *= sc; }
             }
             if (jb >= 0) {
 #pragma unroll
@@ -427,24 +433,32 @@
                     for (int r = 0; r < 16; ++r) { p0[r] = -INFINITY; p1[r] = -INFINITY; }
                 }
             }
-            float mx = fmaxf(p0[0], p1[0]);
-#pragma unroll
-            for (int r = 1; r < 16; ++r) mx = fmaxf(mx, fmaxf(p0[r], p1[r]));
+            float mx = fmaxf(fmaxf(p0[0], p1[0]), p0[1]);
+            mx = fmaxf(fmaxf(mx, p1[1]), p0[2]);
+#pragma unroll
+            for (int r = 2; r < 15; ++r) mx = fmaxf(fmaxf(mx, p1[r]), p0[r + 1]);
+            mx = fmaxf(mx, p1[15]);
             mx = fmaxf(mx, __shfl_xor(mx, 32));
-            const float m_new = fmaxf(m_run, mx);
-            const float alpha = __builtin_amdgcn_exp2f(m_run - m_new);
-            m_run = m_new;
+            if (first || __any(mx > 8.0f)) {
+                const float dl = first ? ((mx == -INFINITY) ? 0.f : mx) : fmaxf(mx, 0.f);
+                mhat += dl;
+#pragma unroll
+                for (int r = 0; r < 16; ++r) { p0[r] -= dl; p1[r] -= dl; negm[r] = -mhat; }
+                if (!first) {
+                    const float alpha = __builtin_amdgcn_exp2f(-dl);
+                    l_run *= alpha;
+                    if (hi == 0) wsf[r32] = alpha;
+#pragma unroll
+                    for (int r = 0; r < 16; ++r) { const float a = wsf[crow(r, hi)];
+#pragma unroll
+                        for (int d0 = 0; d0 < NO; ++d0) o[d0][r] *= a; }
+                }
+                first = false;
+            }
             float ls = 0.f;
 #pragma unroll
-            for (int r = 0; r < 16; ++r) { p0[r] = __builtin_amdgcn_exp2f(p0[r] - m_new); p1[r] = __builtin_amdgcn_exp2f(p1[r] - m_new); ls += p0[r] + p1[r]; }
-            l_run = l_run * alpha + ls;
-            if (!__all(alpha == 1.0f)) {
-                if (hi == 0) wsf[r32] = alpha;
-#pragma unroll
-                for (int r = 0; r < 16; ++r) { const float a = wsf[crow(r, hi)];
-#pragma unroll
-                    for (int d0 = 0; d0 < NO; ++d0) o[d0][r] *= a; }
-            }
+            for (int r = 0; r < 16; ++r) { p0[r] = __builtin_amdgcn_exp2f(p0[r]); p1[r] = __builtin_amdgcn_exp2f(p1[r]); ls += p0[r] + p1[r]; }
+            l_run += ls;
             bf16x8 pa[4];
             pa[0] = pack8(p0, 0); pa[1] = pack8(p0, 8); pa[2] = pack8(p1, 0); pa[3] = pack8(p1, 8);
             const LAS unsigned char* vpb = Vb + ((lane >> 4) & 1) * 32 + (lane & 3) * 8 + (4 * hi + ((lane & 15) >> 2)) * 64;
@@ -563,9 +577,81 @@
         u32x2 w; w.x = pk2(y[0], y[1]); w.y = pk2(y[2], y[3]); *(u32x2*)(brow + 4 * lane + 256 * j) = w; }
 }
 
+#define XB_TMO      128
+#define XB_XCNT(j)  (256  + 64 * (j))
+#define XB_XSUB(j)  (1280 + 64 * (j))
+#define XB_XGEN(j)  (2304 + 64 * (j))
+#define XB_TOP      3328
+#define XB_TOPGEN   3392
+#define XCD_BAR_WORDS 3456
+#define XB_SPIN_CAP (1u << 18)
+
+__device__ __forceinline__ unsigned xb_ld(unsigned* p)              { return __hip_atomic_load(p, __ATOMIC_RELAXED, __HIP_MEMORY_SCOPE_AGENT); }
+__device__ __forceinline__ unsigned xb_add(unsigned* p, unsigned v) { return __hip_atomic_fetch_add(p, v, __ATOMIC_RELAXED, __HIP_MEMORY_SCOPE_AGENT); }
+__device__ __forceinline__ unsigned xb_xcc_id() { return (unsigned)__builtin_amdgcn_s_getreg((3 << 11) | 20) & 0xFu; }
+#define XB_SPIN(cond, bar) do { unsigned _sp = 0; while (cond) { __builtin_amdgcn_s_sleep(1); \
+    if ((++_sp & 255u) == 0u) { if (xb_ld(&(bar)[XB_TMO])) break; if (_sp > XB_SPIN_CAP) { atomicAdd(&(bar)[XB_TMO], 1u); break; } } } } while (0)
+
+struct XcdBarrier {
+    unsigned* bar; unsigned x;
+    volatile LAS unsigned* st;
+};
+
+__device__ __forceinline__ XcdBarrier xcd_barrier_post(unsigned* bar, volatile LAS unsigned* st) {
+    XcdBarrier b; b.bar = bar; b.x = xb_xcc_id(); b.st = st;
+    if (threadIdx.x == 0) (void)xb_add(&bar[XB_XCNT(b.x)], 1u);
+    return b;
+}
+__device__ __forceinline__ void xcd_barrier_complete(unsigned* bar, unsigned x, unsigned& nloc, unsigned& nx) {
+    const unsigned G = gridDim.x * gridDim.y * gridDim.z;
+    unsigned sum, cnt, mine, sp = 0u;
+    for (;;) {
+        sum = 0u; cnt = 0u; mine = 0u;
+#pragma unroll
+        for (unsigned j = 0; j < 16; ++j) { const unsigned c = xb_ld(&bar[XB_XCNT(j)]); sum += c; cnt += (c > 0u) ? 1u : 0u; mine = (j == x) ? c : mine; }
+        if (sum == G) break;
+        __builtin_amdgcn_s_sleep(1);
+        if ((++sp & 255u) == 0u) { if (xb_ld(&bar[XB_TMO])) break; if (sp > XB_SPIN_CAP) { atomicAdd(&bar[XB_TMO], 1u); break; } }
+    }
+    nloc = mine > 0u ? mine : 1u; nx = cnt > 0u ? cnt : 1u;
+}
+
+__device__ __forceinline__ void xcd_barrier(const XcdBarrier& b) {
+    asm volatile("s_waitcnt vmcnt(0)" ::: "memory");
+    __syncthreads();
+    if (threadIdx.x == 0) {
+        unsigned* bar = b.bar;
+        __builtin_amdgcn_s_waitcnt(0);
+        unsigned nloc = b.st[0], nx = b.st[1];
+        if (nloc == 0u) { xcd_barrier_complete(bar, b.x, nloc, nx); b.st[0] = nloc; b.st[1] = nx; }
+        const unsigned old = xb_add(&bar[XB_XSUB(b.x)], 1u);
+        const unsigned gen = old / nloc;
+        if (old + 1u == (gen + 1u) * nloc) {
+            __builtin_amdgcn_fence(__ATOMIC_RELEASE, "agent");
+            asm volatile("s_waitcnt vmcnt(0)" ::: "memory");
+            const unsigned og = xb_add(&bar[XB_TOP], 1u);
+            const unsigned tg = og / nx;
+            if (og + 1u == (tg + 1u) * nx) xb_add(&bar[XB_TOPGEN], 1u);
+            else XB_SPIN(xb_ld(&bar[XB_TOPGEN]) == tg, bar);
+            __builtin_amdgcn_fence(__ATOMIC_ACQUIRE, "agent");
+            xb_add(&bar[XB_XGEN(b.x)], 1u);
+            asm volatile("s_waitcnt vmcnt(0)" ::: "memory");
+        } else {
+            XB_SPIN(xb_ld(&bar[XB_XGEN(b.x)]) == gen, bar);
+            __builtin_amdgcn_fence(__ATOMIC_ACQUIRE, "agent");
+            asm volatile("s_waitcnt vmcnt(0)" ::: "memory");
+        }
+    }
+    __syncthreads();
+}
+
 template <int DQK, int DV, int MODE>
 __device__ __forceinline__ void attn_phase(const bf16_t* Qh, int qp, const bf16_t* Kh, int kp, const bf16_t* Vh, int vp, bf16_t* Oh, int op, float sc, LAS unsigned char* lds, int s) {
     const LAS float* ex = (const LAS float*)(lds + ATT_EXTRA);
+#ifndef REP_ATT
+#define REP_ATT 0
+#endif
+    for (int rep = 0; rep <= REP_ATT; ++rep)
     for (int i = 0; i < 4; ++i) { const int qb = (i == 0) ? s : (i == 1) ? 15 - s : (i == 2) ? 16 + s : 31 - s;
 #ifndef SKIP_ATT
         att::attn_unit<DQK, DV, MODE>(Qh, qp, Kh, kp, Vh, vp, Oh, op, qb, sc, lds, ex, ex);
@@ -573,6 +659,12 @@
     }
 }
 
+#ifndef REP_FFNIN
+#define REP_FFNIN 0
+#endif
+#ifndef REP_QKV
+#define REP_QKV 0
+#endif
 #define GEMM_PHASE(EPI_T, EPI, Aptr, Bptr, Mv, Nv, Kv, AMODE) do { int kv_ = (Kv); asm volatile("" : "+s"(kv_)); pg8::Gemm g_{(Aptr), (Bptr), (Mv), (Nv), kv_, (AMODE)}; pg8::StaticOrder S_; S_.init((Mv), (Nv), G, bx); \
     pg8::gemm_phase<EPI_T, pg8::StaticOrder, true, true>(lds, g_, S_, (EPI)); } while (0)
 
@@ -580,6 +672,13 @@
     extern __shared__ __attribute__((aligned(16))) unsigned char lds_raw[];
     LAS unsigned char* lds = (LAS unsigned char*)lds_raw;
     cg::grid_group grid = cg::this_grid();
+#ifndef REP_SYNC
+#define REP_SYNC 0
+#endif
+    { volatile LAS unsigned* st0 = (volatile LAS unsigned*)(lds + LDS_ST); if (threadIdx.x < 2) st0[threadIdx.x] = 0u; }
+    __syncthreads();
+    const XcdBarrier xbar = xcd_barrier_post((unsigned*)(P.ws + WS_CTL), (volatile LAS unsigned*)(lds + LDS_ST));
+#define GS() do { xcd_barrier(xbar); if (REP_SYNC) xcd_barrier(xbar); } while (0)
     const int G = gridDim.x, bx = blockIdx.x;
     const int vcu = (bx % 8) * (G / 8) + bx / 8;
     const int NGW = G * 8, GT = G * 512;
@@ -609,11 +708,11 @@
         if (layer == 0) {
 #ifndef SKIP_R1
             bf16_t* Q = (bf16_t*)(ws + WS_Q); bf16_t* K = (bf16_t*)(ws + WS_K); bf16_t* V = (bf16_t*)(ws + WS_V); bf16_t* OC = (bf16_t*)(ws + WS_OC);
-            { pg8::EpiB<pg8::EM_QKV_ROT> E{Q, (long)(K - Q), 1024, CSP, nullptr, nullptr}; GEMM_PHASE(pg8::EpiB<pg8::EM_QKV_ROT>, E, HB, WA, T, 3072, 1024, 0); }
-            grid.sync();
+            { pg8::EpiB<pg8::EM_QKV_ROT> E{Q, (long)(K - Q), 1024, CSP, nullptr, nullptr, 0.125f * LOG2E}; for (int rep = 0; rep <= REP_QKV; ++rep) GEMM_PHASE(pg8::EpiB<pg8::EM_QKV_ROT>, E, HB, WA, T, 3072, 1024, 0); }
+            GS();
             { const size_t rb = (size_t)ab * SEQ * 1024;
               attn_phase<64, 128, 0>(Q + rb + ahh * 64, 1024, K + rb + ahh * 64, 1024, V + rb + (ahh >> 1) * 128, 1024, OC + (size_t)(ahh & 1) * T * 1024 + rb + (ahh >> 1) * 128, 1024, 0.125f * LOG2E, lds, as); }
-            grid.sync();
+            GS();
             { IDS const float* lq1 = (const float*)P.in[3]; const float* lk1 = (const float*)P.in[4]; const float* lq2 = (const float*)P.in[5]; const float* lk2 = (const float*)P.in[6]; const float* sg = (const float*)P.in[7];
               const float d1 = wave_sum(lq1[lane] * lk1[lane]), d2 = wave_sum(lq2[lane] * lk2[lane]);
               const float lam = expf(d1) - expf(d2) + 0.2f;
@@ -638,13 +737,13 @@
                   u32x4* po = (u32x4*)(AOw + (size_t)row * 1024 + 16 * lane); po[0] = w0; po[1] = w1;
               }
               AO = AOw; }
-            grid.sync();
+            GS();
 #endif
         } else if (layer == 1) {
 #ifndef SKIP_R2
             bf16_t* Q = (bf16_t*)(ws + WS_Q); bf16_t* K = (bf16_t*)(ws + WS_K); bf16_t* V = (bf16_t*)(ws + WS_V); bf16_t* O = (bf16_t*)(ws + WS_AO);
-            { pg8::EpiB<pg8::EM_FOX> E{Q, (long)(K - Q), 1024, nullptr, LOGF, (const float*)P.in[10]}; GEMM_PHASE(pg8::EpiB<pg8::EM_FOX>, E, HB, WA, T, 3328, 1024, 0); }
-            grid.sync();
+            { pg8::EpiB<pg8::EM_FOX> E{Q, (long)(K - Q), 1024, nullptr, LOGF, (const float*)P.in[10], 0.125f * LOG2E}; GEMM_PHASE(pg8::EpiB<pg8::EM_FOX>, E, HB, WA, T, 3328, 1024, 0); }
+            GS();
             { IDS
               LAS float* kb = (LAS float*)(lds + ATT_EXTRA); LAS float* wt = (LAS float*)(lds + LDS_XB);
               float loc[16]; float run = 0.f;
@@ -664,7 +763,7 @@
               const size_t rb = (size_t)ab * SEQ * 1024;
               attn_phase<64, 64, 1>(Q + rb + ahh * 64, 1024, K + rb + ahh * 64, 1024, V + rb + ahh * 64, 1024, O + rb + ahh * 64, 1024, 0.125f * LOG2E, lds, as); }
             AO = O;
-            grid.sync();
+            GS();
 #endif
         } else if (layer == 2) {
 #ifndef SKIP_R3
@@ -673,7 +772,7 @@
 #ifndef SKIP_R3A
             { pg8::EpiF E{nullptr, CD, 768, 0.f}; GEMM_PHASE(pg8::EpiF, E, HB, WA, T, 768, 1024, 0); }
 #endif
-            grid.sync();
+            GS();
             { IDS const float* gq = (const float*)P.in[13]; const float* gk = (const float*)P.in[14];
               LAS bf16_t* rs = (LAS bf16_t*)(lds + wid * 128);
               for (int row = gw; row < T; row += NGW) {
@@ -697,24 +796,24 @@
                   *(u32x4*)(K + (size_t)row * 1536 + 96 * (lane >> 2) + 64 + 8 * (lane & 3)) = kr;
                   LDS_WAIT(); asm volatile("" ::: "memory");
               } }
-            grid.sync();
+            GS();
 #ifndef SKIP_R3C
-            { pg8::EpiB<pg8::EM_MLA_Q> E{Q, 0, 1536, CSM, nullptr, nullptr}; GEMM_PHASE(pg8::EpiB<pg8::EM_MLA_Q>, E, CQ, WB, T, 1536, 384, 0); }
+            { pg8::EpiB<pg8::EM_MLA_Q> E{Q, 0, 1536, CSM, nullptr, nullptr, 0.10206207261596575f * LOG2E}; GEMM_PHASE(pg8::EpiB<pg8::EM_MLA_Q>, E, CQ, WB, T, 1536, 384, 0); }
 #endif
 #ifndef SKIP_R3D
-            { pg8::EpiB<pg8::EM_MLA_KV> E{K, (long)(V - K), 1536, nullptr, nullptr, nullptr}; GEMM_PHASE(pg8::EpiB<pg8::EM_MLA_KV>, E, CKV, WC, T, 2048, 256, 0); }
-#endif
-            grid.sync();
+            { pg8::EpiB<pg8::EM_MLA_KV> E{K, (long)(V - K), 1536, nullptr, nullptr, nullptr, 1.0f}; GEMM_PHASE(pg8::EpiB<pg8::EM_MLA_KV>, E, CKV, WC, T, 2048, 256, 0); }
+#endif
+            GS();
             { const size_t rb = (size_t)ab * SEQ;
               attn_phase<96, 64, 0>(Q + rb * 1536 + ahh * 96, 1536, K + rb * 1536 + ahh * 96, 1536, V + rb * 1024 + ahh * 64, 1024, O + rb * 1024 + ahh * 64, 1024, 0.10206207261596575f * LOG2E, lds, as); }
             AO = O;
-            grid.sync();
+            GS();
 #endif
         } else {
 #ifndef SKIP_R4
             bf16_t* Q = (bf16_t*)(ws + WS_Q); bf16_t* K = (bf16_t*)(ws + WS_K); bf16_t* V = (bf16_t*)(ws + WS_V); bf16_t* O = (bf16_t*)(ws + WS_AO);
-            { pg8::EpiB<pg8::EM_QKV_ROT> E{Q, (long)(K - Q), 1024, CSP, nullptr, nullptr}; GEMM_PHASE(pg8::EpiB<pg8::EM_QKV_ROT>, E, HB, WA, T, 3072, 1024, 0); }
-            grid.sync();
+            { pg8::EpiB<pg8::EM_QKV_ROT> E{Q, (long)(K - Q), 1024, CSP, nullptr, nullptr, 0.125f * LOG2E}; for (int rep = 0; rep <= REP_QKV; ++rep) GEMM_PHASE(pg8::EpiB<pg8::EM_QKV_ROT>, E, HB, WA, T, 3072, 1024, 0); }
+            GS();
             { IDS for (int task = gw; task < 1024; task += NGW) {
                 const int n = task & 31, bh = task >> 5, b = bh >> 4, h = bh & 15, rsub = lane >> 3, ch = lane & 7;
                 float acc8[8];
@@ -728,36 +827,36 @@
                 for (int e = 0; e < 8; ++e) { float t = acc8[e]; t += __shfl_xor(t, 8); t += __shfl_xor(t, 16); t += __shfl_xor(t, 32); acc8[e] = t * (1.f / 256.f); }
                 if (lane < 8) { float* o = KM + (size_t)task * 64 + 8 * ch; *(f32x4*)o = (f32x4){acc8[0], acc8[1], acc8[2], acc8[3]}; *(f32x4*)(o + 4) = (f32x4){acc8[4], acc8[5], acc8[6], acc8[7]}; }
             } }
-            grid.sync();
+            GS();
             { IDS LAS float* kml = (LAS float*)(lds + ATT_EXTRA);
               for (int e = tid; e < 32 * 64; e += 512) kml[e] = KM[(size_t)abh * 2048 + e];
               __syncthreads();
               const size_t rb = (size_t)ab * SEQ * 1024;
               attn_phase<64, 64, 2>(Q + rb + ahh * 64, 1024, K + rb + ahh * 64, 1024, V + rb + ahh * 64, 1024, O + rb + ahh * 64, 1024, 0.125f * LOG2E, lds, as); }
             AO = O;
-            grid.sync();
+            GS();
 #endif
         }
 #ifndef SKIP_R5
         { pg8::EpiF E{hbase, hf, 1024, ALPHA}; GEMM_PHASE(pg8::EpiF, E, AO, WO, T, 1024, 1024, 0); }
-        grid.sync();
+        GS();
         { IDS const float* g1 = (const float*)P.in[24] + layer * DM; const float* b1 = (const float*)P.in[25] + layer * DM;
           for (int row = gw; row < T; row += NGW) ln_row(hf + (size_t)row * DM, hf + (size_t)row * DM, HB + (size_t)row * DM, g1, b1, lane); }
-        grid.sync();
+        GS();
 #endif
 #ifndef SKIP_R6
         { pg8::EpiConv E{FACT, (const float*)P.in[21] + (size_t)layer * 3 * DFF, (const float*)P.in[22] + (size_t)layer * DFF, (LAS float*)(lds + LDS_XB)};
-          GEMM_PHASE(pg8::EpiConv, E, HB - 2 * 1024, WFIN, 66 * 256, 2 * DFF, 1024, 1); }
-        grid.sync();
+          for (int rep = 0; rep <= REP_FFNIN; ++rep) GEMM_PHASE(pg8::EpiConv, E, HB - 2 * 1024, WFIN, 66 * 256, 2 * DFF, 1024, 1); }
+        GS();
 #endif
 #ifndef SKIP_R7
         { pg8::EpiF E{hf, hf, 1024, ALPHA}; GEMM_PHASE(pg8::EpiF, E, FACT, WFOUT, T, 1024, DFF, 0); }
-        grid.sync();
+        GS();
         { IDS const float* g2 = (const float*)P.in[26] + layer * DM; const float* b2 = (const float*)P.in[27] + layer * DM;
           for (int row = gw; row < T; row += NGW) ln_row(hf + (size_t)row * DM, hf + (size_t)row * DM, HB + (size_t)row * DM, g2, b2, lane);
           if (layer < 3) convert_weights(P, layer + 1, lds, gw, NGW, wid, lane, gtid, GT); }
 #endif
-        if (layer < 3) grid.sync();
+        if (layer < 3) GS();
     }
 }
 
@@ -774,6 +873,7 @@
         if (grid != 256) { fprintf(stderr, "kernel_launch: built for 256 CUs, found %d\n", cus); grid = -1; return; }
     }
     if (grid < 0) return;
+    if (hipMemsetAsync((char*)d_ws + WS_CTL, 0, 65536, stream) != hipSuccess) { fprintf(stderr, "kernel_launch: memset failed\n"); return; }
     Params p{};
     for (int i = 0; i < 28; ++i) p.in[i] = d_in[i];
     p.out = (float*)d_out; p.ws = (unsigned char*)d_ws;
```

Result: faster. 4.663 ms (-14.6%).
